# Kernel optimization log

Hardware: AMD Instinct MI355X
Metric: run time of the kernel (lower is better)

The kernel has to match this reference:

```python
"""One inference step of a hybrid diffusion / flow-matching backbone (1 trunk layer).

Layer (shared weights for context and latent streams):
  adaLN: (shift, scale, gate) x 3 from SiLU(cond) @ w_mod + b_mod; cond = c (latents) or c_ctx (context).
  x += 1/2 * gate1 * SwiGLU1(mod(rms(x)))                        (macaron half-step FFN)
  h  = mod(rms(x)); z = h @ w_in  -> [q | k | v | lru_x | lru_gate | merge gates]
     branch A: 2-D neighbourhood attention (8 heads x 64), min(8,ROWS) x 16 clamped window,
               learned per-head 2-D relative position bias; latent queries also see ALL context keys
               in one softmax; context queries attend densely to context keys only.
     branch B: Hawk RG-LRU (width 1024, 16 blocks), centred width-4 depthwise conv, one scan per
               direction with its own gates/decay, directions summed, times GeLU(lru_gate);
               latent scans start from the direction's final context state.
     merge: sigmoid(gA)*(A @ w_br_attn) + sigmoid(gB)*(B @ w_br_lru), then @ w_out.
  x += gate2 * merge_out
  x += 1/2 * gate3 * SwiGLU2(mod(rms(x)))
final RMSNorm on both streams.

Inputs: x_prompt (BATCH, SEQ, D_MODEL); x_sample (DEC_BATCH, DEC_SEQ, D_MODEL);
  cache_k, cache_v (DEC_BATCH, DEPTH, N_HEADS, PAST_LEN, HEAD_DIM); state_lru (DEC_BATCH, DEPTH, 2, D_LRU);
  c (DEC_BATCH, D_MODEL); c_ctx (D_MODEL,); then weights.
Returns (y_prompt (BATCH, SEQ, D_MODEL), y_sample (DEC_BATCH, DEC_SEQ, D_MODEL),
  new_cache_k (BATCH, DEPTH, N_HEADS, SEQ, HEAD_DIM), new_cache_v (same),
  new_state_lru (BATCH, DEPTH, 2, D_LRU)).
"""
import functools
import jax, jax.numpy as jnp
from jax import lax

D_MODEL = 1024
BATCH = 16
SEQ = 256
DEPTH = 1
DEC_BATCH = 8
DEC_SEQ = 1024
PAST_LEN = 256

GRID_W = 64
N_HEADS = 8
HEAD_DIM = 64
D_ATTN = N_HEADS * HEAD_DIM
WIN_H = 8
WIN_W = 16
D_LRU = 1024
LRU_BLOCKS = 16
LRU_BLOCK = D_LRU // LRU_BLOCKS
CONV_W = 4
LRU_C = 8.0
D_FF = 2816
N_MOD = 9
IN_WIDTH = 3 * D_ATTN + 2 * D_LRU + 2 * D_MODEL
EPS = 1e-6
NEG_INF = -1e30


def rmsnorm(x, g):
    x32 = x.astype(jnp.float32)
    y = x32 * lax.rsqrt(jnp.mean(x32 * x32, axis=-1, keepdims=True) + EPS)
    return (y * g.astype(jnp.float32)).astype(x.dtype)


def modulate(xn, shift, scale):
    return xn * (1 + scale[:, None, :]) + shift[:, None, :]


def swiglu(x, w_in, w_out):
    g, u = jnp.split(x @ w_in, 2, axis=-1)
    return (jax.nn.silu(g) * u) @ w_out


def in_projection(h, w_in):
    b, l, _ = h.shape
    z = h @ w_in
    cuts = [D_ATTN, 2 * D_ATTN, 3 * D_ATTN, 3 * D_ATTN + D_LRU, 3 * D_ATTN + 2 * D_LRU]
    q, k, v, xl, gl, gates = jnp.split(z, cuts, axis=-1)
    q = q.reshape(b, l, N_HEADS, HEAD_DIM)
    k = k.reshape(b, l, N_HEADS, HEAD_DIM)
    v = v.reshape(b, l, N_HEADS, HEAD_DIM)
    return q, k, v, xl, gl, gates


def context_attention(q, k, v):
    s = jnp.einsum('bqhd,bkhd->bhqk', q, k).astype(jnp.float32) * (HEAD_DIM ** -0.5)
    p = jax.nn.softmax(s, axis=-1).astype(v.dtype)
    o = jnp.einsum('bhqk,bkhd->bqhd', p, v)
    return o.reshape(q.shape[0], q.shape[1], D_ATTN)


def neighbourhood_attention(q, k, v, kc, vc, rpb):
    b, l, nh, dh = q.shape
    rows = l // GRID_W
    kh = min(WIN_H, rows)
    scale = HEAD_DIM ** -0.5
    qg = q.reshape(b, rows, GRID_W, nh, dh)
    kg = k.reshape(b, rows, GRID_W, nh, dh)
    vg = v.reshape(b, rows, GRID_W, nh, dh)
    r = jnp.arange(rows)
    row_start = jnp.clip(r - kh // 2, 0, rows - kh)
    key_rows = row_start[:, None] + jnp.arange(kh)[None, :]
    kb = kg[:, key_rows].reshape(b, rows, kh * GRID_W, nh, dh)
    vb = vg[:, key_rows].reshape(b, rows, kh * GRID_W, nh, dh)
    cols = jnp.arange(GRID_W)
    col_start = jnp.clip(cols - WIN_W // 2, 0, GRID_W - WIN_W)
    in_win = (cols[None, :] >= col_start[:, None]) & (cols[None, :] < col_start[:, None] + WIN_W)
    mask = jnp.broadcast_to(in_win[:, None, :], (GRID_W, kh, GRID_W)).reshape(GRID_W, kh * GRID_W)
    dr = key_rows - r[:, None] + (WIN_H - 1)
    dc = jnp.clip(cols[None, :] - cols[:, None], -(WIN_W - 1), WIN_W - 1) + (WIN_W - 1)
    bias = rpb[:, dr[:, None, :, None], dc[None, :, None, :]]
    bias = bias.reshape(nh, rows, GRID_W, kh * GRID_W).astype(jnp.float32)
    s_win = jnp.einsum('brqhd,brkhd->bhrqk', qg, kb).astype(jnp.float32) * scale + bias
    s_win = jnp.where(mask, s_win, NEG_INF)
    s_ctx = jnp.einsum('brqhd,bhkd->bhrqk', qg, kc).astype(jnp.float32) * scale
    p = jax.nn.softmax(jnp.concatenate([s_win, s_ctx], axis=-1), axis=-1).astype(v.dtype)
    nw = kh * GRID_W
    o = (jnp.einsum('bhrqk,brkhd->brqhd', p[..., :nw], vb)
         + jnp.einsum('bhrqk,bhkd->brqhd', p[..., nw:], vc))
    return o.reshape(b, l, D_ATTN)


def dwconv_centred(x, w, bias):
    l = x.shape[1]
    left = CONV_W // 2
    xp = jnp.pad(x, ((0, 0), (left, CONV_W - 1 - left), (0, 0)))
    out = bias
    for j in range(CONV_W):
        out = out + xp[:, j:j + l] * w[j]
    return out


def blockdiag(x, w):
    b, l, _ = x.shape
    xb = x.reshape(b, l, LRU_BLOCKS, LRU_BLOCK)
    return jnp.einsum('blnc,ncd->blnd', xb, w.astype(jnp.float32)).reshape(b, l, D_LRU)


def linear_scan(a, bterm, h0):
    def comb(e1, e2):
        a1, b1 = e1
        a2, b2 = e2
        return a1 * a2, a2 * b1 + b2
    a_cum, b_cum = lax.associative_scan(comb, (a, bterm), axis=1)
    return b_cum + a_cum * h0[:, None, :]


def rglru_direction(xc, wa, ba, wi, bi, lam, h0, reverse):
    xs = xc[:, ::-1] if reverse else xc
    r = jax.nn.sigmoid(blockdiag(xs, wa) + ba.astype(jnp.float32))
    i = jax.nn.sigmoid(blockdiag(xs, wi) + bi.astype(jnp.float32))
    log_a = -LRU_C * r * jax.nn.softplus(-lam.astype(jnp.float32))
    a = jnp.exp(log_a)
    bterm = jnp.sqrt(-jnp.expm1(2.0 * log_a)) * (i * xs)
    h = linear_scan(a, bterm, h0.astype(jnp.float32))
    h_final = h[:, -1]
    if reverse:
        h = h[:, ::-1]
    return h, h_final


def rglru_branch(xl, gl, p, h0_f, h0_b):
    xc = dwconv_centred(xl, p['conv_w'], p['conv_b']).astype(jnp.float32)
    hf, hf_T = rglru_direction(xc, p['lru_wa'][0], p['lru_ba'][0], p['lru_wi'][0], p['lru_bi'][0],
                               p['lru_lambda'][0], h0_f, False)
    hb, hb_T = rglru_direction(xc, p['lru_wa'][1], p['lru_ba'][1], p['lru_wi'][1], p['lru_bi'][1],
                               p['lru_lambda'][1], h0_b, True)
    y = ((hf + hb) * jax.nn.gelu(gl.astype(jnp.float32))).astype(xl.dtype)
    h_final = jnp.stack([hf_T, hb_T], axis=1).astype(xl.dtype)
    return y, h_final


def merge_branches(attn, lru, gates, p):
    g_attn, g_lru = jnp.split(gates, 2, axis=-1)
    m = (jax.nn.sigmoid(g_attn) * (attn @ p['w_br_attn'])
         + jax.nn.sigmoid(g_lru) * (lru @ p['w_br_lru']))
    return m @ p['w_out']


def context_mixer(h, p):
    q, k, v, xl, gl, gates = in_projection(h, p['w_in'])
    attn = context_attention(q, k, v)
    zero = jnp.zeros((h.shape[0], D_LRU), jnp.float32)
    lru, h_final = rglru_branch(xl, gl, p, zero, zero)
    out = merge_branches(attn, lru, gates, p)
    return out, (k.transpose(0, 2, 1, 3), v.transpose(0, 2, 1, 3), h_final)


def latent_mixer(h, p, kc, vc, h0):
    q, k, v, xl, gl, gates = in_projection(h, p['w_in'])
    attn = neighbourhood_attention(q, k, v, kc, vc, p['rpb'])
    lru, _ = rglru_branch(xl, gl, p, h0[:, 0], h0[:, 1])
    return merge_branches(attn, lru, gates, p), None


def apply_layer(x, cond, p, mixer):
    mods = jax.nn.silu(cond) @ p['w_mod'] + p['b_mod']
    s1, sc1, g1, s2, sc2, g2, s3, sc3, g3 = jnp.split(mods, N_MOD, axis=-1)
    h = modulate(rmsnorm(x, p['norm_g'][0]), s1, sc1)
    x = x + 0.5 * g1[:, None, :] * swiglu(h, p['ffn1_w_in'], p['ffn1_w_out'])
    h = modulate(rmsnorm(x, p['norm_g'][1]), s2, sc2)
    out, extras = mixer(h, p)
    x = x + g2[:, None, :] * out
    h = modulate(rmsnorm(x, p['norm_g'][2]), s3, sc3)
    x = x + 0.5 * g3[:, None, :] * swiglu(h, p['ffn2_w_in'], p['ffn2_w_out'])
    return x, extras


def setup_inputs(seed: int = 0) -> dict:
    key = jax.random.key(seed)
    ks = jax.random.split(key, 32)
    f32 = jnp.float32
    nrm = lambda k, shape, s: jax.random.normal(k, shape, f32) * s
    a0 = jax.random.uniform(ks[20], (DEPTH, 2, D_LRU), f32, 0.9, 0.999)
    return {
        'x_prompt': nrm(ks[0], (BATCH, SEQ, D_MODEL), 1.0),
        'x_sample': nrm(ks[1], (DEC_BATCH, DEC_SEQ, D_MODEL), 1.0),
        'cache_k': nrm(ks[2], (DEC_BATCH, DEPTH, N_HEADS, PAST_LEN, HEAD_DIM), 1.0),
        'cache_v': nrm(ks[3], (DEC_BATCH, DEPTH, N_HEADS, PAST_LEN, HEAD_DIM), 1.0),
        'state_lru': nrm(ks[4], (DEC_BATCH, DEPTH, 2, D_LRU), 0.5),
        'c': nrm(ks[5], (DEC_BATCH, D_MODEL), 1.0),
        'c_ctx': nrm(ks[6], (D_MODEL,), 1.0),
        'w_mod': nrm(ks[7], (DEPTH, D_MODEL, N_MOD * D_MODEL), 0.5 * D_MODEL ** -0.5),
        'b_mod': nrm(ks[8], (DEPTH, N_MOD * D_MODEL), 0.02),
        'norm_g': 1.0 + nrm(ks[9], (DEPTH, 3, D_MODEL), 0.02),
        'ffn1_w_in': nrm(ks[10], (DEPTH, D_MODEL, 2 * D_FF), D_MODEL ** -0.5),
        'ffn1_w_out': nrm(ks[11], (DEPTH, D_FF, D_MODEL), D_FF ** -0.5),
        'w_in': nrm(ks[12], (DEPTH, D_MODEL, IN_WIDTH), D_MODEL ** -0.5),
        'rpb': nrm(ks[13], (DEPTH, N_HEADS, 2 * WIN_H - 1, 2 * WIN_W - 1), 0.1),
        'conv_w': nrm(ks[14], (DEPTH, CONV_W, D_LRU), CONV_W ** -0.5),
        'conv_b': nrm(ks[15], (DEPTH, D_LRU), 0.02),
        'lru_wa': nrm(ks[16], (DEPTH, 2, LRU_BLOCKS, LRU_BLOCK, LRU_BLOCK), LRU_BLOCK ** -0.5),
        'lru_ba': nrm(ks[17], (DEPTH, 2, D_LRU), 0.02),
        'lru_wi': nrm(ks[18], (DEPTH, 2, LRU_BLOCKS, LRU_BLOCK, LRU_BLOCK), LRU_BLOCK ** -0.5),
        'lru_bi': nrm(ks[19], (DEPTH, 2, D_LRU), 0.02),
        'lru_lambda': jnp.log(a0) - jnp.log1p(-a0),
        'w_br_attn': nrm(ks[21], (DEPTH, D_ATTN, D_MODEL), D_ATTN ** -0.5),
        'w_br_lru': nrm(ks[22], (DEPTH, D_LRU, D_MODEL), D_LRU ** -0.5),
        'w_out': nrm(ks[23], (DEPTH, D_MODEL, D_MODEL), D_MODEL ** -0.5),
        'ffn2_w_in': nrm(ks[24], (DEPTH, D_MODEL, 2 * D_FF), D_MODEL ** -0.5),
        'ffn2_w_out': nrm(ks[25], (DEPTH, D_FF, D_MODEL), D_FF ** -0.5),
        'final_g': 1.0 + nrm(ks[26], (D_MODEL,), 0.02),
    }


def reference(x_prompt, x_sample, cache_k, cache_v, state_lru, c, c_ctx, w_mod, b_mod, norm_g,
              ffn1_w_in, ffn1_w_out, w_in, rpb, conv_w, conv_b, lru_wa, lru_ba, lru_wi, lru_bi,
              lru_lambda, w_br_attn, w_br_lru, w_out, ffn2_w_in, ffn2_w_out, final_g):
    yp = x_prompt
    ys = x_sample
    ks_, vs_, hs_ = [], [], []
    for l in range(DEPTH):
        p = {
            'w_mod': w_mod[l], 'b_mod': b_mod[l], 'norm_g': norm_g[l],
            'ffn1_w_in': ffn1_w_in[l], 'ffn1_w_out': ffn1_w_out[l], 'w_in': w_in[l], 'rpb': rpb[l],
            'conv_w': conv_w[l], 'conv_b': conv_b[l], 'lru_wa': lru_wa[l], 'lru_ba': lru_ba[l],
            'lru_wi': lru_wi[l], 'lru_bi': lru_bi[l], 'lru_lambda': lru_lambda[l],
            'w_br_attn': w_br_attn[l], 'w_br_lru': w_br_lru[l], 'w_out': w_out[l],
            'ffn2_w_in': ffn2_w_in[l], 'ffn2_w_out': ffn2_w_out[l],
        }
        yp, (k_l, v_l, h_l) = apply_layer(yp, c_ctx[None, :], p, context_mixer)
        ks_.append(k_l)
        vs_.append(v_l)
        hs_.append(h_l)
        mixer = functools.partial(latent_mixer, kc=cache_k[:, l], vc=cache_v[:, l], h0=state_lru[:, l])
        ys, _ = apply_layer(ys, c, p, mixer)
    y_prompt = rmsnorm(yp, final_g)
    y_sample = rmsnorm(ys, final_g)
    new_cache_k = jnp.stack(ks_, axis=1)
    new_cache_v = jnp.stack(vs_, axis=1)
    new_state_lru = jnp.stack(hs_, axis=1)
    return (y_prompt, y_sample, new_cache_k, new_cache_v, new_state_lru)
```

## Files before the change

kernel.hip:

```cpp
#include <hip/hip_runtime.h>
#include <cstdio>
#include <cstdint>

#ifndef MK_N_LAUNCHES
#define MK_N_LAUNCHES 1
#endif

namespace pg8 {
#define PG8_LAS __attribute__((address_space(3)))
typedef unsigned short bf16_t;
typedef short bf16x8 __attribute__((ext_vector_type(8)));
typedef float f32x4 __attribute__((ext_vector_type(4)));
typedef unsigned u32x4 __attribute__((ext_vector_type(4)));
constexpr int BM = 256, BK = 64, HALF = 128, HTB = HALF * BK * 2, STAGE_BYTES = 8 * HTB, NXCD = 8, WGM = 8;

__host__ __device__ __forceinline__ int lds_byte(int r, int c) { const int st = (r >> 4) * 2 + (c >> 5), rr = r & 15, cc = c & 31, ob = rr * 64 + cc * 2; return st * 1024 + (ob ^ (((ob >> 9) & 1) << 5)); }
__host__ __device__ __forceinline__ void stage_rc(int b, int& R, int& C) { const int st = b / 1024, sb = b % 1024, swz = sb ^ (((sb >> 9) & 1) << 5); R = (st >> 1) * 16 + swz / 64; C = (st & 1) * 32 + (swz % 64) / 2; }
__host__ __device__ __forceinline__ int perm32(int rho) { const int n = rho >> 4, i = rho & 15; return 8 * (i >> 2) + 4 * n + (i & 3); }

struct Unit { int pm, pn; };
struct Gemm { const bf16_t* A; const bf16_t* Bt; int M, N, K; };

struct StaticOrder {
    int nM, nN, nwg, G, c;
    __host__ __device__ void init(int M, int N, int G_, int c_) { nM = M / BM; nN = N / BM; nwg = nM * nN; G = G_; c = c_; }
    __host__ __device__ bool next(int i, Unit& u) const {
        const long L = (long)i * G + c; if (L >= nwg) return false;
        int wgid = (int)L; { const int q = nwg / NXCD, r = nwg % NXCD, xcd = wgid % NXCD, off = wgid / NXCD; wgid = (xcd < r ? xcd * (q + 1) : r * (q + 1) + (xcd - r) * q) + off; }
        const int nig = WGM * nN, gid = wgid / nig, fm = gid * WGM, gsz = (nM - fm) < WGM ? (nM - fm) : WGM;
        u.pm = fm + ((wgid % nig) % gsz); u.pn = (wgid % nig) / gsz; return true;
    }
    __device__ __forceinline__ void a_ready(const Unit&) const {}
    __device__ __forceinline__ void done(const Unit&) const {}
};

template <class Epi, class Sched, bool ALIGN_EPI = false, bool SP2 = false>
__device__ __forceinline__ void gemm_phase(PG8_LAS unsigned char* lds, const Gemm g, const Sched& S, const Epi& E) {
    const int tid = threadIdx.x, wid = __builtin_amdgcn_readfirstlane(tid >> 6), lane = tid & 63, wr = wid >> 2, wc = wid & 3, fr = lane & 15, fq = lane >> 4;
    const int K = g.K, nt = K / BK;
    unsigned voffA[2], voffB[2];
#pragma unroll
    for (int i = 0; i < 2; ++i) { int R, C; stage_rc(tid * 16 + i * 8192, R, C); const int Rb = Epi::PERM ? ((R & ~31) + perm32(R & 31)) : R;
        voffA[i] = (unsigned)(R * K + C) * 2u; voffB[i] = (unsigned)(Rb * K + C) * 2u; }
    const size_t kstep = (size_t)(BK * 2);
    const size_t hstep = (size_t)HALF * K * 2;
    const size_t tstep = 2 * hstep;
    const unsigned ldsw = (unsigned)wid * 1024u;
    const int aoff = lds_byte(wr * 64 + fr, fq * 8), boff = lds_byte(wc * 32 + fr, fq * 8);
#define PG8_SA(b, h) (((b) * 2 + (h)) * HTB)
#define PG8_SB(b, h) ((4 + (b) * 2 + (h)) * HTB)
#define PG8_STAGE(bufoff, gbase, voff) do { _Pragma("unroll") for (int _i = 0; _i < 2; ++_i) \
        __builtin_amdgcn_global_load_lds((const unsigned*)((const char*)(gbase) + (voff)[_i]), (PG8_LAS unsigned*)(lds + (bufoff) + ldsw + _i * 8192), 16, 0, 0); } while (0)
#define PG8_LDA(dst, b, h) do { _Pragma("unroll") for (int m = 0; m < 4; ++m) _Pragma("unroll") for (int k = 0; k < 2; ++k) dst[m][k] = *(const PG8_LAS bf16x8*)(lds + PG8_SA(b, h) + aoff + m * 2048 + k * 1024); } while (0)
#define PG8_LDB(dst, b, h) do { _Pragma("unroll") for (int n = 0; n < 2; ++n) _Pragma("unroll") for (int k = 0; k < 2; ++k) dst[n][k] = *(const PG8_LAS bf16x8*)(lds + PG8_SB(b, h) + boff + n * 2048 + k * 1024); } while (0)
#define PG8_MMA(ai, bj, At, Bt) do { __builtin_amdgcn_s_setprio(1); _Pragma("unroll") for (int m = 0; m < 4; ++m) _Pragma("unroll") for (int n = 0; n < 2; ++n) _Pragma("unroll") for (int k = 0; k < 2; ++k) \
        acc[ai][bj][m][n] = __builtin_amdgcn_mfma_f32_16x16x32_bf16(Bt[n][k], At[m][k], acc[ai][bj][m][n], 0, 0, 0); __builtin_amdgcn_s_setprio(0); } while (0)
#define PG8_WAIT_V(n) asm volatile("s_waitcnt vmcnt(" #n ")" ::: "memory")
#define PG8_WAIT_L(n) asm volatile("s_waitcnt lgkmcnt(" #n ")" ::: "memory")
#define PG8_BAR __builtin_amdgcn_s_barrier()
#define PG8_SCHED __builtin_amdgcn_sched_barrier(0)
    Unit cur, nxt; int ui = 0;
    if (!S.next(0, cur)) return;
    f32x4 acc[2][2][4][2];
#pragma unroll
    for (int a = 0; a < 2; ++a)
#pragma unroll
        for (int b = 0; b < 2; ++b)
#pragma unroll
            for (int m = 0; m < 4; ++m)
#pragma unroll
                for (int n = 0; n < 2; ++n) acc[a][b][m][n] = (f32x4){0.f, 0.f, 0.f, 0.f};
    bf16x8 At[4][2], B0[2][2], B1[2][2];
    const char* cA = (const char*)g.A + (size_t)cur.pm * tstep; const char* cB = (const char*)g.Bt + (size_t)cur.pn * tstep;
    S.a_ready(cur);
    if constexpr (SP2) {
        PG8_STAGE(PG8_SB(0, 0), cB, voffB); PG8_STAGE(PG8_SB(0, 1), cB + hstep, voffB); PG8_STAGE(PG8_SA(0, 0), cA, voffA); PG8_STAGE(PG8_SA(0, 1), cA + hstep, voffA);
        if (wr == 1) PG8_BAR;
        PG8_WAIT_V(2); PG8_BAR;
        PG8_STAGE(PG8_SB(1, 0), cB + kstep, voffB); PG8_STAGE(PG8_SA(1, 0), cA + kstep, voffA); PG8_STAGE(PG8_SB(1, 1), cB + hstep + kstep, voffB);
        PG8_WAIT_V(6); PG8_BAR;
    } else {
        PG8_STAGE(PG8_SB(0, 0), cB, voffB); PG8_STAGE(PG8_SA(0, 0), cA, voffA); PG8_STAGE(PG8_SB(0, 1), cB + hstep, voffB); PG8_STAGE(PG8_SA(0, 1), cA + hstep, voffA);
        if (wr == 1) PG8_BAR;
        PG8_WAIT_V(4); PG8_BAR;
        PG8_STAGE(PG8_SB(1, 0), cB + kstep, voffB); PG8_STAGE(PG8_SA(1, 0), cA + kstep, voffA); PG8_STAGE(PG8_SB(1, 1), cB + hstep + kstep, voffB);
        PG8_WAIT_V(6); PG8_BAR;
    }
    for (;;) {
        const bool has_next = S.next(ui + 1, nxt);
        const char* nA = has_next ? (const char*)g.A + (size_t)nxt.pm * tstep : cA; const char* nB = has_next ? (const char*)g.Bt + (size_t)nxt.pn * tstep : cB;
        for (int t = 0; t < nt; t += 2) {
            const bool last = (t == nt - 2);
            const char* a1 = cA + (size_t)(t + 1) * kstep;
            const char* a2 = last ? nA : cA + (size_t)(t + 2) * kstep; const char* b2 = last ? nB : cB + (size_t)(t + 2) * kstep;
            const char* a3 = a2 + kstep; const char* b3 = b2 + kstep;
            if (last && has_next) S.a_ready(nxt);
            if constexpr (SP2) {
            PG8_LDB(B0, 0, 0); PG8_LDB(B1, 0, 1); PG8_SCHED; PG8_LDA(At, 0, 0); PG8_STAGE(PG8_SA(1, 1), a1 + hstep, voffA);
            PG8_WAIT_V(8); PG8_WAIT_L(0); PG8_BAR; PG8_MMA(0, 0, At, B0); PG8_MMA(0, 1, At, B1); PG8_BAR; PG8_SCHED;
            PG8_LDA(At, 0, 1); PG8_STAGE(PG8_SB(0, 0), b2, voffB); PG8_STAGE(PG8_SB(0, 1), b2 + hstep, voffB); PG8_STAGE(PG8_SA(0, 0), a2, voffA);
            PG8_WAIT_V(8); PG8_WAIT_L(0); PG8_BAR; PG8_MMA(1, 0, At, B0); PG8_MMA(1, 1, At, B1); PG8_BAR; PG8_SCHED;
            PG8_LDB(B0, 1, 0); PG8_LDB(B1, 1, 1); PG8_SCHED; PG8_LDA(At, 1, 0); PG8_STAGE(PG8_SA(0, 1), a2 + hstep, voffA);
            PG8_WAIT_V(8); PG8_WAIT_L(0); PG8_BAR; PG8_MMA(0, 0, At, B0); PG8_MMA(0, 1, At, B1); PG8_BAR; PG8_SCHED;
            PG8_LDA(At, 1, 1); PG8_STAGE(PG8_SB(1, 0), b3, voffB); PG8_STAGE(PG8_SB(1, 1), b3 + hstep, voffB); PG8_STAGE(PG8_SA(1, 0), a3, voffA);
            PG8_WAIT_V(8); PG8_WAIT_L(0); PG8_BAR; PG8_MMA(1, 0, At, B0); PG8_MMA(1, 1, At, B1); PG8_BAR; PG8_SCHED;
            } else {
            PG8_LDB(B0, 0, 0); PG8_SCHED; PG8_LDA(At, 0, 0); PG8_STAGE(PG8_SA(1, 1), a1 + hstep, voffA);
            PG8_WAIT_L(8); PG8_BAR; PG8_WAIT_L(0); PG8_MMA(0, 0, At, B0); PG8_BAR; PG8_SCHED;
            PG8_LDB(B1, 0, 1); PG8_STAGE(PG8_SB(0, 0), b2, voffB);
            PG8_BAR; PG8_WAIT_L(0); PG8_MMA(0, 1, At, B1); PG8_BAR;
            PG8_LDA(At, 0, 1); PG8_STAGE(PG8_SA(0, 0), a2, voffA);
            PG8_BAR; PG8_WAIT_L(0); PG8_MMA(1, 0, At, B0); PG8_BAR; PG8_SCHED;
            PG8_STAGE(PG8_SB(0, 1), b2 + hstep, voffB);
            PG8_WAIT_V(6); PG8_BAR; PG8_MMA(1, 1, At, B1); PG8_BAR;
            PG8_LDB(B0, 1, 0); PG8_SCHED; PG8_LDA(At, 1, 0); PG8_STAGE(PG8_SA(0, 1), a2 + hstep, voffA);
            PG8_WAIT_L(8); PG8_BAR; PG8_WAIT_L(0); PG8_MMA(0, 0, At, B0); PG8_BAR; PG8_SCHED;
            PG8_LDB(B1, 1, 1); PG8_STAGE(PG8_SB(1, 0), b3, voffB);
            PG8_BAR; PG8_WAIT_L(0); PG8_MMA(0, 1, At, B1); PG8_BAR;
            PG8_LDA(At, 1, 1); PG8_STAGE(PG8_SA(1, 0), a3, voffA);
            PG8_BAR; PG8_WAIT_L(0); PG8_MMA(1, 0, At, B0); PG8_BAR; PG8_SCHED;
            PG8_STAGE(PG8_SB(1, 1), b3 + hstep, voffB);
            PG8_WAIT_V(6); PG8_BAR; PG8_MMA(1, 1, At, B1); PG8_BAR;
            }
        }
        if constexpr (ALIGN_EPI) { if (wr == 0) PG8_BAR; }
        E(acc, cur, wr, wc, fr, fq); S.done(cur);
        if (!has_next) break;
#pragma unroll
        for (int a = 0; a < 2; ++a)
#pragma unroll
            for (int b = 0; b < 2; ++b)
#pragma unroll
                for (int m = 0; m < 4; ++m)
#pragma unroll
                    for (int n = 0; n < 2; ++n) acc[a][b][m][n] = (f32x4){0.f, 0.f, 0.f, 0.f};
        cur = nxt; cA = nA; cB = nB; ++ui;
        if constexpr (ALIGN_EPI) { if (wr == 1) PG8_BAR; }
    }
    PG8_WAIT_V(0);
    if constexpr (!ALIGN_EPI) { if (wr == 0) PG8_BAR; }
    PG8_BAR;
#undef PG8_SA
#undef PG8_SB
#undef PG8_STAGE
#undef PG8_LDA
#undef PG8_LDB
#undef PG8_MMA
#undef PG8_WAIT_V
#undef PG8_WAIT_L
#undef PG8_BAR
#undef PG8_SCHED
}
}

constexpr int NWAVES = 8;
constexpr int DM = 1024, NCTXB = 16, TCTX = 256, NLATB = 8, TLAT = 1024;
constexpr int MCTX = NCTXB * TCTX  , MLAT = NLATB * TLAT  , MROWS = MCTX + MLAT  ;
constexpr int DFF = 2816, NFF = 2 * DFF  , INW = 5632, DATT = 512, DLRU = 1024, NMODC = 9 * DM  ;
constexpr float EPS = 1e-6f;
constexpr float LOG2E = 1.4426950408889634f;
constexpr float QSCALE = 0.125f * LOG2E;
constexpr int NPH = 14;

constexpr size_t MiB = 1u << 20, HMiB = 1u << 19;
constexpr size_t WS_CTL = 0, CTL_ZERO_BYTES = 1 * MiB;
constexpr size_t WS_MODS = HMiB;
constexpr size_t WS_BT = 2 * MiB;
constexpr size_t WS_W1IN = 4 * MiB, WS_W1OUT = 15 * MiB, WS_WIN = 20 * MiB + HMiB, WS_WBA = 31 * MiB + HMiB, WS_WBL = 32 * MiB + HMiB,
                 WS_WOUT = 34 * MiB + HMiB, WS_W2IN = 36 * MiB + HMiB, WS_W2OUT = 47 * MiB + HMiB, WS_WL = 53 * MiB, WS_CK = 54 * MiB, WS_CVT = 56 * MiB;
constexpr size_t WS_H = 58 * MiB;
constexpr size_t WS_ACT = 82 * MiB;
constexpr size_t WS_Q = 82 * MiB, WS_K = 94 * MiB, WS_VT = 106 * MiB, WS_XL = 118 * MiB, WS_GG = 142 * MiB, WS_SGA = 166 * MiB, WS_SGB = 190 * MiB;
constexpr size_t WS_AO = 214 * MiB, WS_LO = 226 * MiB, WS_END = 250 * MiB;
static_assert(WS_SGA - WS_GG == WS_GG - WS_XL && WS_SGB - WS_SGA == WS_GG - WS_XL, "xl/gg/sga/sgb equally spaced");
constexpr size_t VT_LAT_OFF = (size_t)NCTXB * 8 * 64 * TCTX;
constexpr int CW_TMO = 0, CW_BAR = 4096;

constexpr size_t OUT_Y = 0, OUT_CK = (size_t)MROWS * DM, OUT_CV = OUT_CK + (size_t)NCTXB * 8 * TCTX * 64, OUT_ST = OUT_CV + (size_t)NCTXB * 8 * TCTX * 64;

constexpr int RING_OFF = 0, RING_BYTES = 131072;
constexpr int LDSCTL_OFF = RING_BYTES, MISC_OFF = LDSCTL_OFF + 320;
constexpr int LDS_BYTES = 147456;

#define GAS __attribute__((address_space(1)))
#define LAS __attribute__((address_space(3)))
typedef unsigned short bf16;
typedef unsigned v4u __attribute__((ext_vector_type(4)));
typedef unsigned v2u __attribute__((ext_vector_type(2)));
typedef float f32x4 __attribute__((ext_vector_type(4)));
typedef float f32x16 __attribute__((ext_vector_type(16)));
typedef short bf16x8 __attribute__((ext_vector_type(8)));
typedef short s16x4 __attribute__((ext_vector_type(4)));
typedef GAS unsigned gu32;
#define RLX_AGENT __ATOMIC_RELAXED, __HIP_MEMORY_SCOPE_AGENT
#define LDS_WAIT() asm volatile("s_waitcnt lgkmcnt(0)" ::: "memory")
#define VM_WAIT() asm volatile("s_waitcnt vmcnt(0)" ::: "memory")
typedef float f32x2_t __attribute__((ext_vector_type(2))); typedef __bf16 bf16x2_t __attribute__((ext_vector_type(2)));
__device__ __forceinline__ unsigned pk2(float lo, float hi) { f32x2_t v = {lo, hi}; bf16x2_t b = __builtin_convertvector(v, bf16x2_t); return __builtin_bit_cast(unsigned, b); }
__device__ __forceinline__ bf16 f2bf(float f) { return (bf16)(pk2(f, 0.f) & 0xffffu); }
__device__ __forceinline__ float bf2f(bf16 b) { return __builtin_bit_cast(float, (unsigned)b << 16); }
__device__ __forceinline__ float bflo(unsigned u) { return __builtin_bit_cast(float, u << 16); }
__device__ __forceinline__ float bfhi(unsigned u) { return __builtin_bit_cast(float, u & 0xffff0000u); }
__device__ __forceinline__ float fast_sigmoid(float x) { return __builtin_amdgcn_rcpf(1.f + __builtin_amdgcn_exp2f(-LOG2E * x)); }
__device__ __forceinline__ float silu_f(float x) { return x * fast_sigmoid(x); }
__device__ __forceinline__ float gelu_tanh_f(float x) { const float u = 0.7978845608028654f * (x + 0.044715f * x * x * x); return x * fast_sigmoid(2.f * u); }
__device__ __forceinline__ int crow(int r, int hi) { return (r & 3) + 8 * (r >> 2) + 4 * hi; }
__device__ __forceinline__ float wave_sum(float v) {
#pragma unroll
    for (int o = 1; o < 64; o <<= 1) v += __shfl_xor(v, o);
    return v;
}

#define XB_TMO      128
#define XB_XCNT(j)  (256  + 64 * (j))
#define XB_XSUB(j)  (1280 + 64 * (j))
#define XB_XGEN(j)  (2304 + 64 * (j))
#define XB_TOP      3328
#define XB_TOPGEN   3392
#define XCD_BAR_WORDS 3456
#define XB_SPIN_CAP (1u << 18)
__device__ __forceinline__ unsigned xb_ld(unsigned* p)              { return __hip_atomic_load(p, __ATOMIC_RELAXED, __HIP_MEMORY_SCOPE_AGENT); }
__device__ __forceinline__ unsigned xb_add(unsigned* p, unsigned v) { return __hip_atomic_fetch_add(p, v, __ATOMIC_RELAXED, __HIP_MEMORY_SCOPE_AGENT); }
__device__ __forceinline__ unsigned xb_xcc_id() { return (unsigned)__builtin_amdgcn_s_getreg((3 << 11) | 20) & 0xFu; }
#define XB_SPIN(cond, bar) do { unsigned _sp = 0; while (cond) { __builtin_amdgcn_s_sleep(1); \
    if ((++_sp & 255u) == 0u) { if (xb_ld(&(bar)[XB_TMO])) break; if (_sp > XB_SPIN_CAP) { atomicAdd(&(bar)[XB_TMO], 1u); break; } } } } while (0)
struct XcdBarrier { unsigned* bar; unsigned x; volatile LAS unsigned* st; };
__device__ __forceinline__ XcdBarrier xcd_barrier_post(unsigned* bar, volatile LAS unsigned* st) {
    XcdBarrier b; b.bar = bar; b.x = xb_xcc_id(); b.st = st;
    if (threadIdx.x == 0) (void)xb_add(&bar[XB_XCNT(b.x)], 1u);
    return b;
}
__device__ __forceinline__ void xcd_barrier_complete(unsigned* bar, unsigned x, unsigned& nloc, unsigned& nx) {
    const unsigned G = gridDim.x * gridDim.y * gridDim.z;
    unsigned sum, cnt, mine, sp = 0u;
    for (;;) {
        sum = 0u; cnt = 0u; mine = 0u;
#pragma unroll
        for (unsigned j = 0; j < 16; ++j) { const unsigned c = xb_ld(&bar[XB_XCNT(j)]); sum += c; cnt += (c > 0u) ? 1u : 0u; mine = (j == x) ? c : mine; }
        if (sum == G) break;
        __builtin_amdgcn_s_sleep(1);
        if ((++sp & 255u) == 0u) { if (xb_ld(&bar[XB_TMO])) break; if (sp > XB_SPIN_CAP) { atomicAdd(&bar[XB_TMO], 1u); break; } }
    }
    nloc = mine > 0u ? mine : 1u; nx = cnt > 0u ? cnt : 1u;
}
__device__ __forceinline__ void xcd_barrier(const XcdBarrier& b) {
    asm volatile("s_waitcnt vmcnt(0)" ::: "memory");
    __syncthreads();
    if (threadIdx.x == 0) {
        unsigned* bar = b.bar;
        __builtin_amdgcn_s_waitcnt(0);
        unsigned nloc = b.st[0], nx = b.st[1];
        if (nloc == 0u) { xcd_barrier_complete(bar, b.x, nloc, nx); b.st[0] = nloc; b.st[1] = nx; }
        const unsigned old = xb_add(&bar[XB_XSUB(b.x)], 1u);
        const unsigned gen = old / nloc;
        if (old + 1u == (gen + 1u) * nloc) {
            __builtin_amdgcn_fence(__ATOMIC_RELEASE, "agent");
            asm volatile("s_waitcnt vmcnt(0)" ::: "memory");
            const unsigned og = xb_add(&bar[XB_TOP], 1u);
            const unsigned tg = og / nx;
            if (og + 1u == (tg + 1u) * nx) xb_add(&bar[XB_TOPGEN], 1u);
            else XB_SPIN(xb_ld(&bar[XB_TOPGEN]) == tg, bar);
            __builtin_amdgcn_fence(__ATOMIC_ACQUIRE, "agent");
            xb_add(&bar[XB_XGEN(b.x)], 1u);
            asm volatile("s_waitcnt vmcnt(0)" ::: "memory");
        } else {
            XB_SPIN(xb_ld(&bar[XB_XGEN(b.x)]) == gen, bar);
            __builtin_amdgcn_fence(__ATOMIC_ACQUIRE, "agent");
            asm volatile("s_waitcnt vmcnt(0)" ::: "memory");
        }
    }
    __syncthreads();
}

struct Args { const float* in[27]; float* out; unsigned char* ws; int ph_lo, ph_hi, li, pad; };
struct Frame {
    LAS unsigned char* lds;
    int tid, lane, wave, G;
    unsigned char* ws; float* out;
};
enum { I_XP = 0, I_XS, I_CACHE_K, I_CACHE_V, I_STATE, I_C, I_CCTX, I_WMOD, I_BMOD, I_NORMG, I_F1IN, I_F1OUT, I_WIN, I_RPB, I_CONVW, I_CONVB, I_LRUWA, I_LRUBA, I_LRUWI, I_LRUBI, I_LRULAM,
       I_WBRA, I_WBRL, I_WOUT, I_F2IN, I_F2OUT, I_FINALG };
#define WSB(F, off) ((bf16*)((F).ws + (off)))
#define WSF(F, off) ((float*)((F).ws + (off)))

using pg8::Unit;
__device__ __forceinline__ int unit_modrow(int pm) { return pm < 16 ? 8 : ((pm - 16) >> 2); }

struct EpiSwiglu {
    static constexpr bool PERM = true, AFTER_DRAIN = false;
    bf16* O;
    __device__ __forceinline__ void operator()(const f32x4 (&acc)[2][2][4][2], const Unit& u, int wr, int wc, int fr, int fq) const {
        const int row0 = u.pm * 256 + wr * 64 + fr, col0 = u.pn * 128 + wc * 32 + 8 * fq;
#pragma unroll
        for (int ai = 0; ai < 2; ++ai)
#pragma unroll
            for (int m = 0; m < 4; ++m) {
                const f32x4 g0 = acc[ai][0][m][0], g1 = acc[ai][0][m][1], u0 = acc[ai][1][m][0], u1 = acc[ai][1][m][1];
                v4u w;
                w.x = pk2(silu_f(g0[0]) * u0[0], silu_f(g0[1]) * u0[1]); w.y = pk2(silu_f(g0[2]) * u0[2], silu_f(g0[3]) * u0[3]);
                w.z = pk2(silu_f(g1[0]) * u1[0], silu_f(g1[1]) * u1[1]); w.w = pk2(silu_f(g1[2]) * u1[2], silu_f(g1[3]) * u1[3]);
                *(v4u*)(O + (size_t)(row0 + ai * 128 + m * 16) * DFF + col0) = w;
            }
    }
};
struct EpiResid {
    static constexpr bool PERM = false, AFTER_DRAIN = false;
    const float* base_ctx; const float* base_lat; float* out; const float* gate; float coef;
    __device__ __forceinline__ void operator()(const f32x4 (&acc)[2][2][4][2], const Unit& u, int wr, int wc, int fr, int fq) const {
        const int rl0 = wr * 64 + fr, col0 = u.pn * 256 + wc * 32 + 4 * fq;
        const float* bp = (u.pm < 16 ? base_ctx + (size_t)u.pm * 256 * DM : base_lat + (size_t)(u.pm - 16) * 256 * DM) + col0;
        float* op = out + (size_t)u.pm * 256 * DM + col0;
        const float* gp = gate + (size_t)unit_modrow(u.pm) * NMODC + col0;
        f32x4 gv[2][2];
#pragma unroll
        for (int bj = 0; bj < 2; ++bj)
#pragma unroll
            for (int n = 0; n < 2; ++n) gv[bj][n] = *(const f32x4*)(gp + bj * 128 + n * 16) * coef;
#pragma unroll
        for (int ai = 0; ai < 2; ++ai)
#pragma unroll
            for (int m = 0; m < 4; ++m) { const size_t ro = (size_t)(rl0 + ai * 128 + m * 16) * DM;
#pragma unroll
                for (int bj = 0; bj < 2; ++bj)
#pragma unroll
                    for (int n = 0; n < 2; ++n) { const f32x4 b = *(const f32x4*)(bp + ro + bj * 128 + n * 16); *(f32x4*)(op + ro + bj * 128 + n * 16) = b + gv[bj][n] * acc[ai][bj][m][n]; } }
    }
};
struct EpiInProj {
    static constexpr bool PERM = true, AFTER_DRAIN = false;
    bf16 *q  , *vT, *xl  ; float *ock  ;
    __device__ __forceinline__ void operator()(const f32x4 (&acc)[2][2][4][2], const Unit& u, int wr, int wc, int fr, int fq) const {
        const int pn = u.pn, pm = u.pm;
        const int rl0 = wr * 64 + fr, lc0 = wc * 32 + 8 * fq;
        if (pn < 4) {
            const bool isq = pn < 2; const float sc = isq ? QSCALE : 1.f;
            bf16* dst = q + (isq ? (size_t)0 : (size_t)(WS_K - WS_Q) / 2) + (size_t)pm * 256 * DATT + (pn & 1) * 256 + lc0;
#pragma unroll
            for (int ai = 0; ai < 2; ++ai)
#pragma unroll
                for (int m = 0; m < 4; ++m) { const int rl = rl0 + ai * 128 + m * 16;
#pragma unroll
                    for (int bj = 0; bj < 2; ++bj) { const f32x4 v0 = acc[ai][bj][m][0] * sc, v1 = acc[ai][bj][m][1] * sc;
                        v4u w; w.x = pk2(v0[0], v0[1]); w.y = pk2(v0[2], v0[3]); w.z = pk2(v1[0], v1[1]); w.w = pk2(v1[2], v1[3]);
                        *(v4u*)(dst + (size_t)rl * DATT + bj * 128) = w;
                        if (!isq && pm < 16) { const int c = (pn & 1) * 256 + bj * 128 + lc0, hh = c >> 6, d = c & 63;
                            float* o = ock + (((size_t)pm * 8 + hh) * 256 + rl) * 64 + d; *(f32x4*)o = v0; *(f32x4*)(o + 4) = v1; } } }
        } else if (pn < 6) {
            int T, t0; bf16* vb;
            if (pm < 16) { T = TCTX; t0 = 0; vb = vT + (size_t)pm * 8 * 64 * TCTX; }
            else { const int lr = (pm - 16) * 256; T = TLAT; t0 = lr & 1023; vb = vT + VT_LAT_OFF + (size_t)(lr >> 10) * 8 * 64 * TLAT; }
#pragma unroll
            for (int ai = 0; ai < 2; ++ai)
#pragma unroll
                for (int m = 0; m < 4; ++m) { const int rl = rl0 + ai * 128 + m * 16;
#pragma unroll
                    for (int bj = 0; bj < 2; ++bj) { const f32x4 v0 = acc[ai][bj][m][0], v1 = acc[ai][bj][m][1];
                        const int c = (pn & 1) * 256 + bj * 128 + lc0;
                        bf16* p = vb + (size_t)c * T + t0 + rl;
                        p[0] = f2bf(v0[0]); p[(size_t)T] = f2bf(v0[1]); p[(size_t)2 * T] = f2bf(v0[2]); p[(size_t)3 * T] = f2bf(v0[3]);
                        p[(size_t)4 * T] = f2bf(v1[0]); p[(size_t)5 * T] = f2bf(v1[1]); p[(size_t)6 * T] = f2bf(v1[2]); p[(size_t)7 * T] = f2bf(v1[3]);
                        if (pm < 16) { const int hh = c >> 6, d = c & 63;
                            float* o = ock + (OUT_CV - OUT_CK) + (((size_t)pm * 8 + hh) * 256 + rl) * 64 + d; *(f32x4*)o = v0; *(f32x4*)(o + 4) = v1; } } }
        } else {
            const int grp = (pn - 6) >> 2;
            bf16* dst = xl + (size_t)grp * ((WS_GG - WS_XL) / 2) + (size_t)pm * 256 * DM + ((pn - 6) & 3) * 256 + lc0;
#pragma unroll
            for (int ai = 0; ai < 2; ++ai)
#pragma unroll
                for (int m = 0; m < 4; ++m) { const int rl = rl0 + ai * 128 + m * 16;
#pragma unroll
                    for (int bj = 0; bj < 2; ++bj) { f32x4 v0 = acc[ai][bj][m][0], v1 = acc[ai][bj][m][1];
                        if (grp == 1) {
#pragma unroll
                            for (int e = 0; e < 4; ++e) { v0[e] = gelu_tanh_f(v0[e]); v1[e] = gelu_tanh_f(v1[e]); }
                        } else if (grp >= 2) {
#pragma unroll
                            for (int e = 0; e < 4; ++e) { v0[e] = fast_sigmoid(v0[e]); v1[e] = fast_sigmoid(v1[e]); }
                        }
                        v4u w; w.x = pk2(v0[0], v0[1]); w.y = pk2(v0[2], v0[3]); w.z = pk2(v1[0], v1[1]); w.w = pk2(v1[2], v1[3]);
                        *(v4u*)(dst + (size_t)rl * DM + bj * 128) = w; } }
        }
    }
};
template <bool ADD> struct EpiMerge {
    static constexpr bool PERM = true, AFTER_DRAIN = false;
    const bf16* sg; bf16* mb;
    __device__ __forceinline__ void operator()(const f32x4 (&acc)[2][2][4][2], const Unit& u, int wr, int wc, int fr, int fq) const {
        const int row0 = u.pm * 256 + wr * 64 + fr, col0 = u.pn * 256 + wc * 32 + 8 * fq;
#pragma unroll
        for (int ai = 0; ai < 2; ++ai)
#pragma unroll
            for (int m = 0; m < 4; ++m)
#pragma unroll
                for (int bj = 0; bj < 2; ++bj) {
                    const size_t off = (size_t)(row0 + ai * 128 + m * 16) * DM + col0 + bj * 128;
                    const v4u s = *(const v4u*)(sg + off);
                    const f32x4 a0 = acc[ai][bj][m][0], a1 = acc[ai][bj][m][1];
                    float r[8] = {bflo(s.x) * a0[0], bfhi(s.x) * a0[1], bflo(s.y) * a0[2], bfhi(s.y) * a0[3], bflo(s.z) * a1[0], bfhi(s.z) * a1[1], bflo(s.w) * a1[2], bfhi(s.w) * a1[3]};
                    if (ADD) { const v4u o = *(const v4u*)(mb + off);
                        r[0] += bflo(o.x); r[1] += bfhi(o.x); r[2] += bflo(o.y); r[3] += bfhi(o.y); r[4] += bflo(o.z); r[5] += bfhi(o.z); r[6] += bflo(o.w); r[7] += bfhi(o.w); }
                    v4u w; w.x = pk2(r[0], r[1]); w.y = pk2(r[2], r[3]); w.z = pk2(r[4], r[5]); w.w = pk2(r[6], r[7]);
                    *(v4u*)(mb + off) = w;
                }
    }
};

__device__ __forceinline__ void p0_transpose_item(const float* W, int K, int N, bf16* WT, int ldt, int swiglu_perm, LAS float* scr, int item, int lane) {
    const int nblk = N / 32, kb = item / nblk, nb = item % nblk, k0 = 64 * kb, n0 = 32 * nb;
    int drow0 = n0;
    if (swiglu_perm) { const int half = N >> 1, isu = n0 >= half ? 1 : 0, j0 = n0 - isu * half; drow0 = (j0 >> 7) * 256 + isu * 128 + (j0 & 127); }
#pragma unroll 8
    for (int i = 0; i < 32; ++i) { const int kk = 2 * i + (lane >> 5); scr[kk * 33 + (lane & 31)] = W[(size_t)(k0 + kk) * N + n0 + (lane & 31)]; }
    LDS_WAIT(); asm volatile("" ::: "memory");
    const int c = lane & 7;
#pragma unroll
    for (int j = 0; j < 4; ++j) { const int n = (lane >> 3) + 8 * j; const LAS float* s = scr + (8 * c) * 33 + n;
        v4u o; o.x = pk2(s[0 * 33], s[1 * 33]); o.y = pk2(s[2 * 33], s[3 * 33]); o.z = pk2(s[4 * 33], s[5 * 33]); o.w = pk2(s[6 * 33], s[7 * 33]);
        *(GAS v4u*)(WT + (size_t)(drow0 + n) * ldt + k0 + 8 * c) = o; }
    LDS_WAIT(); asm volatile("" ::: "memory");
}
__device__ __forceinline__ void p0_mods_item(const float* c, const float* cctx, const float* w_mod, const float* b_mod, float* mods, LAS float* scr, int item, int lane) {
    const int cg = item >> 3, kc = item & 7, n = cg * 64 + lane, k0 = kc * 128;
#pragma unroll
    for (int r = 0; r < 9; ++r)
#pragma unroll
        for (int hf = 0; hf < 2; ++hf) { const int kk = lane + 64 * hf; const float cv = (r < 8) ? c[r * DM + k0 + kk] : cctx[k0 + kk]; scr[r * 128 + kk] = silu_f(cv); }
    LDS_WAIT(); asm volatile("" ::: "memory");
    float acc[9];
#pragma unroll
    for (int r = 0; r < 9; ++r) acc[r] = 0.f;
    const float* wp = w_mod + (size_t)k0 * NMODC + n;
#pragma unroll 4
    for (int kk = 0; kk < 128; kk += 4) {
        const float w0 = wp[(size_t)(kk + 0) * NMODC], w1 = wp[(size_t)(kk + 1) * NMODC], w2 = wp[(size_t)(kk + 2) * NMODC], w3 = wp[(size_t)(kk + 3) * NMODC];
#pragma unroll
        for (int r = 0; r < 9; ++r) { const f32x4 s = *(const LAS f32x4*)(scr + r * 128 + kk); acc[r] += s[0] * w0 + s[1] * w1 + s[2] * w2 + s[3] * w3; }
    }
    const float bm = (kc == 0) ? b_mod[n] : 0.f;
#pragma unroll
    for (int r = 0; r < 9; ++r) __hip_atomic_fetch_add(mods + (size_t)r * NMODC + n, acc[r] + bm, __ATOMIC_RELAXED, __HIP_MEMORY_SCOPE_AGENT);
    LDS_WAIT(); asm volatile("" ::: "memory");
}
__device__ __forceinline__ void p0_prep(const Frame& F, const Args& A) {
    LAS float* scr = (LAS float*)(F.lds + RING_OFF + F.wave * 16384);
    const int gw = blockIdx.x * NWAVES + F.wave, NGW = F.G * NWAVES, lane = F.lane;
    constexpr int N_MODS = 144 * 8;
    constexpr int N_FIN = (DM / 64) * (NFF / 32), N_FOUT = (DFF / 64) * (DM / 32), N_WIN = (DM / 64) * (INW / 32), N_WBA = (DATT / 64) * (DM / 32), N_WBL = (DLRU / 64) * (DM / 32), N_WOUT = (DM / 64) * (DM / 32);
    constexpr int N_WL = 2 * 2 * 16 * 2;
    constexpr int N_CVT = 64 * 8;
    constexpr int N_CK = 512;
    constexpr int N_BT = 8 * 15 * 4;
    constexpr int NITEMS = N_MODS + 2 * N_FIN + 2 * N_FOUT + N_WIN + N_WBA + N_WBL + N_WOUT + N_WL + N_CVT + N_CK + N_BT;
    for (int it = gw; it < NITEMS; it += NGW) {
        int r = it;
        if (r < N_MODS) { p0_mods_item(A.in[I_C], A.in[I_CCTX], A.in[I_WMOD], A.in[I_BMOD], WSF(F, WS_MODS), scr, r, lane); continue; } r -= N_MODS;
        if (r < N_FIN) { p0_transpose_item(A.in[I_F1IN], DM, NFF, WSB(F, WS_W1IN), DM, 1, scr, r, lane); continue; } r -= N_FIN;
        if (r < N_FIN) { p0_transpose_item(A.in[I_F2IN], DM, NFF, WSB(F, WS_W2IN), DM, 1, scr, r, lane); continue; } r -= N_FIN;
        if (r < N_WIN) { p0_transpose_item(A.in[I_WIN], DM, INW, WSB(F, WS_WIN), DM, 0, scr, r, lane); continue; } r -= N_WIN;
        if (r < N_FOUT) { p0_transpose_item(A.in[I_F1OUT], DFF, DM, WSB(F, WS_W1OUT), DFF, 0, scr, r, lane); continue; } r -= N_FOUT;
        if (r < N_FOUT) { p0_transpose_item(A.in[I_F2OUT], DFF, DM, WSB(F, WS_W2OUT), DFF, 0, scr, r, lane); continue; } r -= N_FOUT;
        if (r < N_WBA) { p0_transpose_item(A.in[I_WBRA], DATT, DM, WSB(F, WS_WBA), DATT, 0, scr, r, lane); continue; } r -= N_WBA;
        if (r < N_WBL) { p0_transpose_item(A.in[I_WBRL], DLRU, DM, WSB(F, WS_WBL), DLRU, 0, scr, r, lane); continue; } r -= N_WBL;
        if (r < N_WOUT) { p0_transpose_item(A.in[I_WOUT], DM, DM, WSB(F, WS_WOUT), DM, 0, scr, r, lane); continue; } r -= N_WOUT;
        if (r < N_WL) {
            const int blk = r >> 1, sub = r & 1, mat = blk >> 5, dn = blk & 31;
            const float* src = (mat == 0 ? A.in[I_LRUWA] : A.in[I_LRUWI]) + (size_t)dn * 4096;
            bf16* dst = WSB(F, WS_WL) + ((size_t)((dn >> 4) * 2 + mat) * 16 + (dn & 15)) * 4096;
            p0_transpose_item(src, 64, 64, dst, 64, 0, scr, sub, lane); continue; } r -= N_WL;
        if (r < N_CVT) { const int bh = r >> 3, sub = r & 7;
            p0_transpose_item(A.in[I_CACHE_V] + (size_t)bh * 256 * 64, 256, 64, WSB(F, WS_CVT) + (size_t)bh * 64 * 256, 256, 0, scr, sub, lane); continue; } r -= N_CVT;
        if (r < N_CK) { const float* ck = A.in[I_CACHE_K]; bf16* CK = WSB(F, WS_CK);
#pragma unroll
            for (int i = 0; i < 4; ++i) { const size_t idx = (size_t)r * 2048 + i * 512 + lane * 8; const f32x4 a = *(const f32x4*)(ck + idx), b = *(const f32x4*)(ck + idx + 4);
                v4u w; w.x = pk2(a[0], a[1]); w.y = pk2(a[2], a[3]); w.z = pk2(b[0], b[1]); w.w = pk2(b[2], b[3]); *(v4u*)(CK + idx) = w; }
            continue; } r -= N_CK;
        {
            const float* rpb = A.in[I_RPB]; float* BT = WSF(F, WS_BT);
            const int kt = r & 1, qt = (r >> 1) & 1, hd = r >> 2;
            const int qc = qt * 32 + (lane & 31), hh = lane >> 5;
            const int cs = min(max(qc - 8, 0), 48);
#pragma unroll
            for (int reg = 0; reg < 16; ++reg) { const int kcol = kt * 32 + crow(reg, hh);
                const bool inw = (kcol >= cs) && (kcol < cs + 16);
                const int dc = min(max(kcol - qc, -15), 15) + 15;
                BT[((size_t)r * 16 + reg) * 64 + lane] = inw ? rpb[(size_t)hd * 31 + dc] * LOG2E : -1e30f; }
        }
    }
}

template <int MODE> __device__ __forceinline__ void norm_phase(const Frame& F, const float* xctx, const float* xlat, const float* g, int ni, bf16* H, float* Y) {
    const int gw = blockIdx.x * NWAVES + F.wave, NGW = F.G * NWAVES, lane = F.lane;
    const float* mods = WSF(F, WS_MODS);
    for (int m = gw; m < MROWS; m += NGW) {
        const float* xrow = (m < MCTX) ? xctx + (size_t)m * DM : xlat + (size_t)(m - MCTX) * DM;
        const f32x4* xr = (const f32x4*)xrow + lane;
        f32x4 v[4]; float s = 0.f;
#pragma unroll
        for (int j = 0; j < 4; ++j) { v[j] = xr[64 * j]; s += (v[j][0] * v[j][0] + v[j][1] * v[j][1]) + (v[j][2] * v[j][2] + v[j][3] * v[j][3]); }
        const float rstd = 1.0f / sqrtf(wave_sum(s) * (1.f / DM) + EPS);
        if (MODE == 0) {
            const int mr = (m < MCTX) ? 8 : ((m - MCTX) >> 10);
            const float* sh = mods + (size_t)mr * NMODC + (3 * ni) * DM; const float* sc = sh + DM;
            unsigned long long* o8 = (unsigned long long*)(H + (size_t)m * DM) + lane;
#pragma unroll
            for (int j = 0; j < 4; ++j) { const int col = 4 * lane + 256 * j;
                const f32x4 gv = *(const f32x4*)(g + col), sv = *(const f32x4*)(sc + col), hv = *(const f32x4*)(sh + col);
                const f32x4 y = v[j] * rstd * gv * (sv + 1.0f) + hv;
                o8[64 * j] = (unsigned long long)pk2(y[0], y[1]) | ((unsigned long long)pk2(y[2], y[3]) << 32); }
        } else {
            f32x4* yr = (f32x4*)(Y + (size_t)m * DM) + lane;
#pragma unroll
            for (int j = 0; j < 4; ++j) { const int col = 4 * lane + 256 * j; const f32x4 gv = *(const f32x4*)(g + col); yr[64 * j] = v[j] * rstd * gv; }
        }
    }
}

__device__ __forceinline__ void conv_phase(const Frame& F, const float* conv_w, const float* conv_b) {
    const bf16* XL = WSB(F, WS_XL); bf16* XC = WSB(F, WS_H);
    const size_t nthreads = (size_t)F.G * NWAVES * 64, t0 = (size_t)blockIdx.x * NWAVES * 64 + F.tid;
    for (size_t it = t0; it < (size_t)MROWS * 128; it += nthreads) {
        const int row = (int)(it >> 7), cg = (int)(it & 127), c0 = cg * 8;
        int t, T; if (row < MCTX) { t = row & 255; T = TCTX; } else { t = (row - MCTX) & 1023; T = TLAT; }
        float acc[8];
        { const f32x4 b0 = *(const f32x4*)(conv_b + c0), b1 = *(const f32x4*)(conv_b + c0 + 4);
          acc[0] = b0[0]; acc[1] = b0[1]; acc[2] = b0[2]; acc[3] = b0[3]; acc[4] = b1[0]; acc[5] = b1[1]; acc[6] = b1[2]; acc[7] = b1[3]; }
#pragma unroll
        for (int j = 0; j < 4; ++j) { const int tt = t - 2 + j;
            if (tt >= 0 && tt < T) {
                const v4u x = *(const v4u*)(XL + (size_t)(row - 2 + j) * DM + c0);
                const f32x4 w0 = *(const f32x4*)(conv_w + j * DLRU + c0), w1 = *(const f32x4*)(conv_w + j * DLRU + c0 + 4);
                acc[0] += bflo(x.x) * w0[0]; acc[1] += bfhi(x.x) * w0[1]; acc[2] += bflo(x.y) * w0[2]; acc[3] += bfhi(x.y) * w0[3];
                acc[4] += bflo(x.z) * w1[0]; acc[5] += bfhi(x.z) * w1[1]; acc[6] += bflo(x.w) * w1[2]; acc[7] += bfhi(x.w) * w1[3]; } }
        v4u w; w.x = pk2(acc[0], acc[1]); w.y = pk2(acc[2], acc[3]); w.z = pk2(acc[4], acc[5]); w.w = pk2(acc[6], acc[7]);
        *(v4u*)(XC + (size_t)row * DM + c0) = w;
    }
}

#define MFMA16(a, b, c) __builtin_amdgcn_mfma_f32_16x16x32_bf16((a), (b), (c), 0, 0, 0)
#define MFMA32(a, b, c) __builtin_amdgcn_mfma_f32_32x32x16_bf16((a), (b), (c), 0, 0, 0)
#define LRU_GATE(pa, pi, xcv, kd, A_, B_) do { const float r_ = fast_sigmoid(pa), i_ = fast_sigmoid(pi); A_ = __builtin_amdgcn_exp2f(r_ * (kd)); \
    B_ = __builtin_amdgcn_sqrtf(fmaxf(1.f - A_ * A_, 0.f)) * (i_ * (xcv)); } while (0)
__device__ __forceinline__ void lru_unit(const Frame& F, const Args& A, int s, int n, int g, int lane) {
    const int d16 = lane & 15, q4 = lane >> 4;
    const int T = (s < 16) ? TCTX : TLAT, CL = T >> 2, NTL = CL >> 2;
    const int rb = (s < 16) ? s * TCTX : MCTX + (s - 16) * TLAT;
    const int ch = 64 * n + 16 * g + d16;
    const int qa = d16 >> 2, sa = d16 & 3;
    const bf16* xa = WSB(F, WS_H) + (size_t)(rb + qa * CL + sa) * DM + 64 * n + 8 * q4;
    const bf16* wb = WSB(F, WS_WL) + ((size_t)n * 64 + 16 * g + d16) * 64 + 8 * q4;
    bf16x8 Bid[2];
#pragma unroll
    for (int ks = 0; ks < 2; ++ks)
#pragma unroll
        for (int j = 0; j < 8; ++j) Bid[ks][j] = (32 * ks + 8 * q4 + j == 16 * g + d16) ? (short)0x3F80 : (short)0;
    const float baf = A.in[I_LRUBA][ch], bif = A.in[I_LRUBI][ch], bab = A.in[I_LRUBA][DLRU + ch], bib = A.in[I_LRUBI][DLRU + ch];
    const float kdf = -8.f * LOG2E * log1pf(expf(-A.in[I_LRULAM][ch])), kdb = -8.f * LOG2E * log1pf(expf(-A.in[I_LRULAM][DLRU + ch]));
    float h0f = 0.f, h0b = 0.f;
    if (s >= 16) { h0f = A.in[I_STATE][(size_t)((s - 16) * 2 + 0) * DLRU + ch]; h0b = A.in[I_STATE][(size_t)((s - 16) * 2 + 1) * DLRU + ch]; }
    const f32x4 z4 = {0.f, 0.f, 0.f, 0.f};
    float Hf, Hb;
    {
        bf16x8 Baf[2], Bif[2], Bab[2], Bib[2];
#pragma unroll
        for (int ks = 0; ks < 2; ++ks) { Baf[ks] = *(const bf16x8*)(wb + (size_t)(0 * 16) * 4096 + 32 * ks); Bif[ks] = *(const bf16x8*)(wb + (size_t)(1 * 16) * 4096 + 32 * ks);
            Bab[ks] = *(const bf16x8*)(wb + (size_t)(2 * 16) * 4096 + 32 * ks); Bib[ks] = *(const bf16x8*)(wb + (size_t)(3 * 16) * 4096 + 32 * ks); }
        float Pf = 1.f, Qf = 0.f, Pb = 1.f, Qb = 0.f;
        for (int j = 0; j < NTL; ++j) {
            const bf16x8 a0 = *(const bf16x8*)(xa + (size_t)(4 * j) * DM), a1 = *(const bf16x8*)(xa + (size_t)(4 * j) * DM + 32);
            f32x4 caf = MFMA16(a0, Baf[0], z4), cif = MFMA16(a0, Bif[0], z4), cab = MFMA16(a0, Bab[0], z4), cib = MFMA16(a0, Bib[0], z4), cx = MFMA16(a0, Bid[0], z4);
            caf = MFMA16(a1, Baf[1], caf); cif = MFMA16(a1, Bif[1], cif); cab = MFMA16(a1, Bab[1], cab); cib = MFMA16(a1, Bib[1], cib); cx = MFMA16(a1, Bid[1], cx);
#pragma unroll
            for (int r = 0; r < 4; ++r) { float a, b;
                LRU_GATE(caf[r] + baf, cif[r] + bif, cx[r], kdf, a, b); Qf = a * Qf + b; Pf *= a;
                LRU_GATE(cab[r] + bab, cib[r] + bib, cx[r], kdb, a, b); Qb = Qb + Pb * b; Pb *= a; }
        }
        { float h = h0f; Hf = h;
#pragma unroll
          for (int c = 0; c < 4; ++c) { const float p = __shfl(Pf, d16 + 16 * c), qq = __shfl(Qf, d16 + 16 * c); if (c == q4) Hf = h; h = p * h + qq; } }
        { float h = h0b; Hb = h;
#pragma unroll
          for (int c = 3; c >= 0; --c) { const float p = __shfl(Pb, d16 + 16 * c), qq = __shfl(Qb, d16 + 16 * c); if (c == q4) Hb = h; h = p * h + qq; } }
    }
    bf16* lo = WSB(F, WS_LO) + (size_t)(rb + q4 * CL) * DM + ch;
    const bf16* gg = WSB(F, WS_GG) + (size_t)(rb + q4 * CL) * DM + ch;
    {
        bf16x8 Ba[2], Bi[2];
#pragma unroll
        for (int ks = 0; ks < 2; ++ks) { Ba[ks] = *(const bf16x8*)(wb + (size_t)(0 * 16) * 4096 + 32 * ks); Bi[ks] = *(const bf16x8*)(wb + (size_t)(1 * 16) * 4096 + 32 * ks); }
        float h = Hf;
        for (int j = 0; j < NTL; ++j) {
            const bf16x8 a0 = *(const bf16x8*)(xa + (size_t)(4 * j) * DM), a1 = *(const bf16x8*)(xa + (size_t)(4 * j) * DM + 32);
            f32x4 ca = MFMA16(a0, Ba[0], z4), ci = MFMA16(a0, Bi[0], z4), cx = MFMA16(a0, Bid[0], z4);
            ca = MFMA16(a1, Ba[1], ca); ci = MFMA16(a1, Bi[1], ci); cx = MFMA16(a1, Bid[1], cx);
#pragma unroll
            for (int r = 0; r < 4; ++r) { float a, b; LRU_GATE(ca[r] + baf, ci[r] + bif, cx[r], kdf, a, b); h = a * h + b; lo[(size_t)(4 * j + r) * DM] = f2bf(h); }
        }
        if (s < 16 && q4 == 3) F.out[OUT_ST + (size_t)(s * 2 + 0) * DLRU + ch] = h;
    }
    {
        bf16x8 Ba[2], Bi[2];
#pragma unroll
        for (int ks = 0; ks < 2; ++ks) { Ba[ks] = *(const bf16x8*)(wb + (size_t)(2 * 16) * 4096 + 32 * ks); Bi[ks] = *(const bf16x8*)(wb + (size_t)(3 * 16) * 4096 + 32 * ks); }
        float h = Hb;
        for (int j = NTL - 1; j >= 0; --j) {
            const bf16x8 a0 = *(const bf16x8*)(xa + (size_t)(4 * j) * DM), a1 = *(const bf16x8*)(xa + (size_t)(4 * j) * DM + 32);
            f32x4 ca = MFMA16(a0, Ba[0], z4), ci = MFMA16(a0, Bi[0], z4), cx = MFMA16(a0, Bid[0], z4);
            ca = MFMA16(a1, Ba[1], ca); ci = MFMA16(a1, Bi[1], ci); cx = MFMA16(a1, Bid[1], cx);
#pragma unroll
            for (int r = 3; r >= 0; --r) { float a, b; LRU_GATE(ca[r] + bab, ci[r] + bib, cx[r], kdb, a, b); h = a * h + b;
                const size_t o = (size_t)(4 * j + r) * DM; const float y = (bf2f(lo[o]) + h) * bf2f(gg[o]); lo[o] = f2bf(y); }
        }
        if (s < 16 && q4 == 0) F.out[OUT_ST + (size_t)(s * 2 + 1) * DLRU + ch] = h;
    }
}

#define ATT_TILE(Kp, kpitch, VTp, vpitch, biasp) do { \
    f32x16 s_; \
    if (biasp) { _Pragma("unroll") for (int i_ = 0; i_ < 16; ++i_) s_[i_] = (biasp)[i_ * 64 + lane]; } \
    else { _Pragma("unroll") for (int i_ = 0; i_ < 16; ++i_) s_[i_] = 0.f; } \
    _Pragma("unroll") for (int ks_ = 0; ks_ < 4; ++ks_) { const bf16x8 kf_ = *(const bf16x8*)((Kp) + (size_t)r32 * (kpitch) + 16 * ks_ + 8 * hh); s_ = MFMA32(kf_, qf[ks_], s_); } \
    float tm_ = fmaxf(fmaxf(s_[0], s_[1]), fmaxf(s_[2], s_[3])); \
    _Pragma("unroll") for (int i_ = 4; i_ < 16; i_ += 4) tm_ = fmaxf(tm_, fmaxf(fmaxf(s_[i_], s_[i_ + 1]), fmaxf(s_[i_ + 2], s_[i_ + 3]))); \
    tm_ = fmaxf(tm_, __shfl_xor(tm_, 32)); \
    const float mn_ = fmaxf(mrun, tm_); const float al_ = __builtin_amdgcn_exp2f(mrun - mn_); mrun = mn_; \
    float ps_ = 0.f; \
    _Pragma("unroll") for (int i_ = 0; i_ < 16; ++i_) { s_[i_] = __builtin_amdgcn_exp2f(s_[i_] - mn_); ps_ += s_[i_]; } \
    lrun = lrun * al_ + ps_; \
    _Pragma("unroll") for (int i_ = 0; i_ < 16; ++i_) { o0[i_] *= al_; o1[i_] *= al_; } \
    v4u pa_, pb_; \
    pa_.x = pk2(s_[0], s_[1]); pa_.y = pk2(s_[2], s_[3]); pa_.z = pk2(s_[4], s_[5]); pa_.w = pk2(s_[6], s_[7]); \
    pb_.x = pk2(s_[8], s_[9]); pb_.y = pk2(s_[10], s_[11]); pb_.z = pk2(s_[12], s_[13]); pb_.w = pk2(s_[14], s_[15]); \
    const bf16x8 p0_ = __builtin_bit_cast(bf16x8, pa_), p1_ = __builtin_bit_cast(bf16x8, pb_); \
    { const bf16* vp_ = (VTp) + (size_t)r32 * (vpitch) + 4 * hh; \
      s16x4 l0_ = *(const s16x4*)vp_, h0_ = *(const s16x4*)(vp_ + 8), l1_ = *(const s16x4*)(vp_ + 16), h1_ = *(const s16x4*)(vp_ + 24); \
      o0 = MFMA32(__builtin_shufflevector(l0_, h0_, 0, 1, 2, 3, 4, 5, 6, 7), p0_, o0); \
      o0 = MFMA32(__builtin_shufflevector(l1_, h1_, 0, 1, 2, 3, 4, 5, 6, 7), p1_, o0); \
      const bf16* vq_ = vp_ + (size_t)32 * (vpitch); \
      s16x4 l2_ = *(const s16x4*)vq_, h2_ = *(const s16x4*)(vq_ + 8), l3_ = *(const s16x4*)(vq_ + 16), h3_ = *(const s16x4*)(vq_ + 24); \
      o1 = MFMA32(__builtin_shufflevector(l2_, h2_, 0, 1, 2, 3, 4, 5, 6, 7), p0_, o1); \
      o1 = MFMA32(__builtin_shufflevector(l3_, h3_, 0, 1, 2, 3, 4, 5, 6, 7), p1_, o1); } \
} while (0)

__device__ __forceinline__ void attn_unit(const Frame& F, int type, int b, int h, int qt, int lane) {
    const int r32 = lane & 31, hh = lane >> 5;
    const int qrow = (type == 0) ? b * TCTX + qt * 32 + r32 : MCTX + b * TLAT + qt * 32 + r32;
    bf16x8 qf[4];
#pragma unroll
    for (int ks = 0; ks < 4; ++ks) qf[ks] = *(const bf16x8*)(WSB(F, WS_Q) + (size_t)qrow * DATT + h * 64 + 16 * ks + 8 * hh);
    f32x16 o0, o1;
#pragma unroll
    for (int i = 0; i < 16; ++i) { o0[i] = 0.f; o1[i] = 0.f; }
    float mrun = -1e30f, lrun = 0.f;
    const float* nobias = nullptr;
    if (type == 0) {
        const bf16* Kb = WSB(F, WS_K) + (size_t)(b * TCTX) * DATT + h * 64;
        const bf16* Vb = WSB(F, WS_VT) + (size_t)(b * 8 + h) * 64 * TCTX;
        for (int kt = 0; kt < 8; ++kt) ATT_TILE(Kb + (size_t)(kt * 32) * DATT, DATT, Vb + kt * 32, TCTX, nobias);
    } else {
        const bf16* Kc = WSB(F, WS_CK) + (size_t)(b * 8 + h) * 256 * 64;
        const bf16* Vc = WSB(F, WS_CVT) + (size_t)(b * 8 + h) * 64 * 256;
        for (int kt = 0; kt < 8; ++kt) ATT_TILE(Kc + (size_t)(kt * 32) * 64, 64, Vc + kt * 32, 256, nobias);
        const int r = qt >> 1, qh = qt & 1, rs = min(max(r - 4, 0), 8);
        const bf16* Kb = WSB(F, WS_K) + (size_t)(MCTX + b * TLAT) * DATT + h * 64;
        const bf16* Vb = WSB(F, WS_VT) + VT_LAT_OFF + (size_t)(b * 8 + h) * 64 * TLAT;
        const float* BT = WSF(F, WS_BT);
        for (int kk = 0; kk < 16; ++kk) { const int kr = rs + (kk >> 1), kc = kk & 1, tok = kr * 64 + kc * 32;
            const float* bp = BT + ((size_t)(((h * 15 + (kr - r + 7)) * 2 + qh) * 2 + kc)) * 1024;
            ATT_TILE(Kb + (size_t)tok * DATT, DATT, Vb + tok, TLAT, bp); }
    }
    const float lt = lrun + __shfl_xor(lrun, 32);
    const float inv = 1.f / lt;
    bf16* op = WSB(F, WS_AO) + (size_t)qrow * DATT + h * 64 + 4 * hh;
#pragma unroll
    for (int g4 = 0; g4 < 4; ++g4) {
        v2u w0, w1;
        w0.x = pk2(o0[4 * g4] * inv, o0[4 * g4 + 1] * inv); w0.y = pk2(o0[4 * g4 + 2] * inv, o0[4 * g4 + 3] * inv);
        w1.x = pk2(o1[4 * g4] * inv, o1[4 * g4 + 1] * inv); w1.y = pk2(o1[4 * g4 + 2] * inv, o1[4 * g4 + 3] * inv);
        *(v2u*)(op + 8 * g4) = w0; *(v2u*)(op + 32 + 8 * g4) = w1;
    }
}

__device__ __forceinline__ void mixing_phase(const Frame& F, const Args& A) {
    const int lane = F.lane, wave = F.wave;
    constexpr int N_LRU_LONG = 8 * 64, N_LRU_SHORT = 16 * 64, N_NA = 8 * 8 * 32, N_CA = 16 * 8 * 8;
    if (wave < 2) {
        for (int u = blockIdx.x * 2 + wave; u < N_LRU_LONG; u += F.G * 2) { const int s = 16 + (u >> 6), ng = u & 63; lru_unit(F, A, s, ng >> 2, ng & 3, lane); }
    } else {
        const int slot = blockIdx.x * 6 + (wave - 2), nslot = F.G * 6;
        for (int u = slot; u < N_LRU_SHORT + N_NA + N_CA; u += nslot) {
            int r = u;
            if (r < N_LRU_SHORT) { const int s = r >> 6, ng = r & 63; lru_unit(F, A, s, ng >> 2, ng & 3, lane); continue; } r -= N_LRU_SHORT;
            if (r < N_NA) { attn_unit(F, 1, r >> 8, (r >> 5) & 7, r & 31, lane); continue; } r -= N_NA;
            attn_unit(F, 0, r >> 6, (r >> 3) & 7, r & 7, lane);
        }
    }
}

__global__ void __launch_bounds__(NWAVES * 64, 2) hybrid_fwd(Args args) {
    extern __shared__ __attribute__((aligned(16))) unsigned char lds[];
    Frame F;
    F.lds = (LAS unsigned char*)lds;
    F.tid = threadIdx.x; F.lane = F.tid & 63; F.wave = __builtin_amdgcn_readfirstlane(F.tid >> 6); F.G = gridDim.x;
    F.ws = args.ws; F.out = args.out;
    for (int u = F.tid; u < (LDS_BYTES - LDSCTL_OFF) / 4; u += NWAVES * 64) ((LAS unsigned*)(F.lds + LDSCTL_OFF))[u] = 0u;
    __syncthreads();
    volatile LAS unsigned* MISC = (volatile LAS unsigned*)(F.lds + MISC_OFF);
    XcdBarrier bar; bar.bar = (unsigned*)(F.ws + WS_CTL) + CW_BAR; bar.x = 0; bar.st = nullptr;
    const bool use_bar = (args.ph_hi - args.ph_lo) > 1;
    if (use_bar) bar = xcd_barrier_post((unsigned*)(F.ws + WS_CTL) + CW_BAR, MISC + 8);
    const int lo = args.ph_lo, hi = args.ph_hi;
#define IN(k) (lo <= (k) && (k) < hi)
#define SEAM(k) do { if ((k) + 1 < hi) xcd_barrier(bar); } while (0)
    float* const xres = F.out + OUT_Y;
    float* const xres_lat = xres + (size_t)MCTX * DM;

    if (IN(0)) { p0_prep(F, args); SEAM(0); }
    if (IN(1)) { norm_phase<0>(F, args.in[I_XP], args.in[I_XS], args.in[I_NORMG], 0, WSB(F, WS_H), nullptr); SEAM(1); }
    if (IN(2)) {
        pg8::Gemm g{WSB(F, WS_H), WSB(F, WS_W1IN), MROWS, NFF, DM}; pg8::StaticOrder S; S.init(MROWS, NFF, F.G, (int)blockIdx.x);
        EpiSwiglu E{WSB(F, WS_ACT)};
        pg8::gemm_phase<EpiSwiglu, pg8::StaticOrder, true, true>(F.lds + RING_OFF, g, S, E); SEAM(2); }
    if (IN(3)) {
        pg8::Gemm g{WSB(F, WS_ACT), WSB(F, WS_W1OUT), MROWS, DM, DFF}; pg8::StaticOrder S; S.init(MROWS, DM, F.G, (int)blockIdx.x);
        EpiResid E{args.in[I_XP], args.in[I_XS], xres, WSF(F, WS_MODS) + 2 * DM, 0.5f};
        pg8::gemm_phase<EpiResid, pg8::StaticOrder, true, true>(F.lds + RING_OFF, g, S, E); SEAM(3); }
    if (IN(4)) { norm_phase<0>(F, xres, xres_lat, args.in[I_NORMG] + DM, 1, WSB(F, WS_H), nullptr); SEAM(4); }
    if (IN(5)) {
        pg8::Gemm g{WSB(F, WS_H), WSB(F, WS_WIN), MROWS, INW, DM}; pg8::StaticOrder S; S.init(MROWS, INW, F.G, (int)blockIdx.x);
        EpiInProj E{WSB(F, WS_Q), WSB(F, WS_VT), WSB(F, WS_XL), F.out + OUT_CK};
        pg8::gemm_phase<EpiInProj, pg8::StaticOrder, true, true>(F.lds + RING_OFF, g, S, E); SEAM(5); }
    if (IN(6)) { conv_phase(F, args.in[I_CONVW], args.in[I_CONVB]); SEAM(6); }
    if (IN(7)) { mixing_phase(F, args); SEAM(7); }
    if (IN(8)) {
        pg8::StaticOrder S; S.init(MROWS, DM, F.G, (int)blockIdx.x);
        { pg8::Gemm g{WSB(F, WS_AO), WSB(F, WS_WBA), MROWS, DM, DATT}; EpiMerge<false> E{WSB(F, WS_SGA), WSB(F, WS_H)};
          pg8::gemm_phase<EpiMerge<false>, pg8::StaticOrder, true, true>(F.lds + RING_OFF, g, S, E); }
        { pg8::Gemm g{WSB(F, WS_LO), WSB(F, WS_WBL), MROWS, DM, DLRU}; EpiMerge<true> E{WSB(F, WS_SGB), WSB(F, WS_H)};
          pg8::gemm_phase<EpiMerge<true>, pg8::StaticOrder, true, true>(F.lds + RING_OFF, g, S, E); }
        SEAM(8); }
    if (IN(9)) {
        pg8::Gemm g{WSB(F, WS_H), WSB(F, WS_WOUT), MROWS, DM, DM}; pg8::StaticOrder S; S.init(MROWS, DM, F.G, (int)blockIdx.x);
        EpiResid E{xres, xres_lat, xres, WSF(F, WS_MODS) + 5 * DM, 1.0f};
        pg8::gemm_phase<EpiResid, pg8::StaticOrder, true, true>(F.lds + RING_OFF, g, S, E); SEAM(9); }
    if (IN(10)) { norm_phase<0>(F, xres, xres_lat, args.in[I_NORMG] + 2 * DM, 2, WSB(F, WS_H), nullptr); SEAM(10); }
    if (IN(11)) {
        pg8::Gemm g{WSB(F, WS_H), WSB(F, WS_W2IN), MROWS, NFF, DM}; pg8::StaticOrder S; S.init(MROWS, NFF, F.G, (int)blockIdx.x);
        EpiSwiglu E{WSB(F, WS_ACT)};
        pg8::gemm_phase<EpiSwiglu, pg8::StaticOrder, true, true>(F.lds + RING_OFF, g, S, E); SEAM(11); }
    if (IN(12)) {
        pg8::Gemm g{WSB(F, WS_ACT), WSB(F, WS_W2OUT), MROWS, DM, DFF}; pg8::StaticOrder S; S.init(MROWS, DM, F.G, (int)blockIdx.x);
        EpiResid E{xres, xres_lat, xres, WSF(F, WS_MODS) + 8 * DM, 0.5f};
        pg8::gemm_phase<EpiResid, pg8::StaticOrder, true, true>(F.lds + RING_OFF, g, S, E); SEAM(12); }
    if (IN(13)) { norm_phase<1>(F, xres, xres_lat, args.in[I_FINALG], 0, nullptr, xres); }
#undef IN
#undef SEAM
}

extern "C" void kernel_launch(void* const* d_in, const int* in_sizes, int n_in, void* d_out, int out_size, void* d_ws, size_t ws_size, hipStream_t stream) {
    static int grid = 0;
    if (grid == 0) {
        if (n_in != 27 || ws_size < WS_END) { fprintf(stderr, "kernel_launch: unexpected inputs (n_in %d, ws %zu)\n", n_in, ws_size); grid = -1; return; }
        int dev = 0, cus = 0, per_cu = 0;
        if (hipGetDevice(&dev) != hipSuccess || hipDeviceGetAttribute(&cus, hipDeviceAttributeMultiprocessorCount, dev) != hipSuccess) { grid = -1; return; }
        if (hipFuncSetAttribute((const void*)hybrid_fwd, hipFuncAttributeMaxDynamicSharedMemorySize, LDS_BYTES) != hipSuccess) { fprintf(stderr, "kernel_launch: hipFuncSetAttribute failed\n"); grid = -1; return; }
        if (hipOccupancyMaxActiveBlocksPerMultiprocessor(&per_cu, (const void*)hybrid_fwd, NWAVES * 64, LDS_BYTES) != hipSuccess || per_cu < 1)
            fprintf(stderr, "kernel_launch: note: occupancy query reports %d workgroups per CU\n", per_cu);
        (void)hipGetLastError();
        grid = cus;
    }
    if (grid < 0) return;
    if (hipMemsetAsync((char*)d_ws + WS_CTL, 0, CTL_ZERO_BYTES, stream) != hipSuccess) { fprintf(stderr, "kernel_launch: memset failed\n"); return; }
    Args a{};
    for (int i = 0; i < 27; ++i) a.in[i] = (const float*)d_in[i];
    a.out = (float*)d_out; a.ws = (unsigned char*)d_ws;
    constexpr int NL = MK_N_LAUNCHES;
    for (int li = 0; li < NL; ++li) {
        a.ph_lo = (NL == 1) ? 0 : li; a.ph_hi = (NL == 1) ? NPH : li + 1; a.li = 0;
        hipLaunchKernelGGL(hybrid_fwd, dim3(grid), dim3(NWAVES * 64), LDS_BYTES, stream, a);
        const hipError_t le = hipPeekAtLastError();
        if (le != hipSuccess) { fprintf(stderr, "kernel_launch: launch %d failed: %s\n", li, hipGetErrorName(le)); break; }
    }
}
```

Measured before the change: 1.208 ms.

## Restructure mixing phase: split LRU scans across waves, workgroup attention, batched norms

Splits each RG-LRU channel group scan across several waves. Per-wave chunk carries are exchanged through LDS with epoch-flag spin waits, and gate coefficients are stashed in LDS as fp16 pairs so the reverse and forward passes run without recomputing the MFMA projections. Attention moves to whole-workgroup units with double-buffered K/V tiles, and norm_phase processes six rows per wave with batched shuffle reductions. The change also adds probe macros for repeated phases and variant switches, plus a padding item in the bias-table prep. It trades a serial per-wave scan for more parallelism, at the cost of fp16 rounding of gates, LDS spin synchronisation, and a silent early return when the grid is not a multiple of eight.

```diff
diff --git a/kernel.hip b/kernel.hip
--- a/kernel.hip
+++ b/kernel.hip
@@ -441,7 +441,7 @@
     for (int r = 0; r < 9; ++r) __hip_atomic_fetch_add(mods + (size_t)r * NMODC + n, acc[r] + bm, __ATOMIC_RELAXED, __HIP_MEMORY_SCOPE_AGENT);
     LDS_WAIT(); asm volatile("" ::: "memory");
 }
-__device__ __forceinline__ void p0_prep(const Frame& F, const Args& A) {
+__device__ __forceinline__ void p0_prep(const Frame& F, const Args& A, bool do_mods) {
     LAS float* scr = (LAS float*)(F.lds + RING_OFF + F.wave * 16384);
     const int gw = blockIdx.x * NWAVES + F.wave, NGW = F.G * NWAVES, lane = F.lane;
     constexpr int N_MODS = 144 * 8;
@@ -449,11 +449,11 @@
     constexpr int N_WL = 2 * 2 * 16 * 2;
     constexpr int N_CVT = 64 * 8;
     constexpr int N_CK = 512;
-    constexpr int N_BT = 8 * 15 * 4;
+    constexpr int N_BT = 8 * 15 * 4 + 1;
     constexpr int NITEMS = N_MODS + 2 * N_FIN + 2 * N_FOUT + N_WIN + N_WBA + N_WBL + N_WOUT + N_WL + N_CVT + N_CK + N_BT;
     for (int it = gw; it < NITEMS; it += NGW) {
         int r = it;
-        if (r < N_MODS) { p0_mods_item(A.in[I_C], A.in[I_CCTX], A.in[I_WMOD], A.in[I_BMOD], WSF(F, WS_MODS), scr, r, lane); continue; } r -= N_MODS;
+        if (r < N_MODS) { if (do_mods) p0_mods_item(A.in[I_C], A.in[I_CCTX], A.in[I_WMOD], A.in[I_BMOD], WSF(F, WS_MODS), scr, r, lane); continue; } r -= N_MODS;
         if (r < N_FIN) { p0_transpose_item(A.in[I_F1IN], DM, NFF, WSB(F, WS_W1IN), DM, 1, scr, r, lane); continue; } r -= N_FIN;
         if (r < N_FIN) { p0_transpose_item(A.in[I_F2IN], DM, NFF, WSB(F, WS_W2IN), DM, 1, scr, r, lane); continue; } r -= N_FIN;
         if (r < N_WIN) { p0_transpose_item(A.in[I_WIN], DM, INW, WSB(F, WS_WIN), DM, 0, scr, r, lane); continue; } r -= N_WIN;
@@ -483,7 +483,7 @@
             for (int reg = 0; reg < 16; ++reg) { const int kcol = kt * 32 + crow(reg, hh);
                 const bool inw = (kcol >= cs) && (kcol < cs + 16);
                 const int dc = min(max(kcol - qc, -15), 15) + 15;
-                BT[((size_t)r * 16 + reg) * 64 + lane] = inw ? rpb[(size_t)hd * 31 + dc] * LOG2E : -1e30f; }
+                BT[((size_t)r * 16 + reg) * 64 + lane] = (r >= 480) ? 0.f : (inw ? rpb[(size_t)(hd < 120 ? hd : 0) * 31 + dc] * LOG2E : -1e30f); }
         }
     }
 }
@@ -491,26 +491,50 @@
 template <int MODE> __device__ __forceinline__ void norm_phase(const Frame& F, const float* xctx, const float* xlat, const float* g, int ni, bf16* H, float* Y) {
     const int gw = blockIdx.x * NWAVES + F.wave, NGW = F.G * NWAVES, lane = F.lane;
     const float* mods = WSF(F, WS_MODS);
-    for (int m = gw; m < MROWS; m += NGW) {
-        const float* xrow = (m < MCTX) ? xctx + (size_t)m * DM : xlat + (size_t)(m - MCTX) * DM;
-        const f32x4* xr = (const f32x4*)xrow + lane;
-        f32x4 v[4]; float s = 0.f;
-#pragma unroll
-        for (int j = 0; j < 4; ++j) { v[j] = xr[64 * j]; s += (v[j][0] * v[j][0] + v[j][1] * v[j][1]) + (v[j][2] * v[j][2] + v[j][3] * v[j][3]); }
-        const float rstd = 1.0f / sqrtf(wave_sum(s) * (1.f / DM) + EPS);
-        if (MODE == 0) {
-            const int mr = (m < MCTX) ? 8 : ((m - MCTX) >> 10);
-            const float* sh = mods + (size_t)mr * NMODC + (3 * ni) * DM; const float* sc = sh + DM;
-            unsigned long long* o8 = (unsigned long long*)(H + (size_t)m * DM) + lane;
-#pragma unroll
-            for (int j = 0; j < 4; ++j) { const int col = 4 * lane + 256 * j;
-                const f32x4 gv = *(const f32x4*)(g + col), sv = *(const f32x4*)(sc + col), hv = *(const f32x4*)(sh + col);
-                const f32x4 y = v[j] * rstd * gv * (sv + 1.0f) + hv;
-                o8[64 * j] = (unsigned long long)pk2(y[0], y[1]) | ((unsigned long long)pk2(y[2], y[3]) << 32); }
-        } else {
-            f32x4* yr = (f32x4*)(Y + (size_t)m * DM) + lane;
-#pragma unroll
-            for (int j = 0; j < 4; ++j) { const int col = 4 * lane + 256 * j; const f32x4 gv = *(const f32x4*)(g + col); yr[64 * j] = v[j] * rstd * gv; }
+    constexpr int NR = 6;
+    for (int row0 = gw * NR; row0 < MROWS; row0 += NGW * NR) {
+        f32x4 v[NR][4];
+#pragma unroll
+        for (int r = 0; r < NR; ++r) { const int m = row0 + r; const f32x4* xr = (const f32x4*)((m < MCTX) ? xctx + (size_t)m * DM : xlat + (size_t)(m - MCTX) * DM) + lane;
+#pragma unroll
+            for (int j = 0; j < 4; ++j) v[r][j] = xr[64 * j]; }
+        const int mr0 = (row0 < MCTX) ? 8 : ((row0 - MCTX) >> 10), mr5 = (row0 + NR - 1 < MCTX) ? 8 : ((row0 + NR - 1 - MCTX) >> 10);
+        f32x4 gv[4], sv[4], hv[4];
+#pragma unroll
+        for (int j = 0; j < 4; ++j) { const int col = 4 * lane + 256 * j; gv[j] = *(const f32x4*)(g + col);
+            if (MODE == 0) { const float* sh = mods + (size_t)mr0 * NMODC + (3 * ni) * DM + col; hv[j] = *(const f32x4*)sh; sv[j] = *(const f32x4*)(sh + DM); } }
+        float rstd[NR];
+#pragma unroll
+        for (int r = 0; r < NR; ++r) { float s = 0.f;
+#pragma unroll
+            for (int j = 0; j < 4; ++j) s += (v[r][j][0] * v[r][j][0] + v[r][j][1] * v[r][j][1]) + (v[r][j][2] * v[r][j][2] + v[r][j][3] * v[r][j][3]);
+            rstd[r] = s; }
+#pragma unroll
+        for (int o = 1; o < 64; o <<= 1) {
+#pragma unroll
+            for (int r = 0; r < NR; ++r) rstd[r] += __shfl_xor(rstd[r], o); }
+#pragma unroll
+        for (int r = 0; r < NR; ++r) rstd[r] = 1.0f / sqrtf(rstd[r] * (1.f / DM) + EPS);
+#pragma unroll
+        for (int r = 0; r < NR; ++r) { const int m = row0 + r;
+            if (MODE == 0) {
+                unsigned long long* o8 = (unsigned long long*)(H + (size_t)m * DM) + lane;
+                if (mr0 == mr5) {
+#pragma unroll
+                    for (int j = 0; j < 4; ++j) { const f32x4 y = v[r][j] * rstd[r] * gv[j] * (sv[j] + 1.0f) + hv[j];
+                        o8[64 * j] = (unsigned long long)pk2(y[0], y[1]) | ((unsigned long long)pk2(y[2], y[3]) << 32); }
+                } else {
+                    const int mr = (m < MCTX) ? 8 : ((m - MCTX) >> 10);
+#pragma unroll
+                    for (int j = 0; j < 4; ++j) { const float* sh = mods + (size_t)mr * NMODC + (3 * ni) * DM + 4 * lane + 256 * j;
+                        const f32x4 y = v[r][j] * rstd[r] * gv[j] * (*(const f32x4*)(sh + DM) + 1.0f) + *(const f32x4*)sh;
+                        o8[64 * j] = (unsigned long long)pk2(y[0], y[1]) | ((unsigned long long)pk2(y[2], y[3]) << 32); }
+                }
+            } else {
+                f32x4* yr = (f32x4*)(Y + (size_t)m * DM) + lane;
+#pragma unroll
+                for (int j = 0; j < 4; ++j) yr[64 * j] = v[r][j] * rstd[r] * gv[j];
+            }
         }
     }
 }
@@ -538,112 +562,132 @@
 
 #define MFMA16(a, b, c) __builtin_amdgcn_mfma_f32_16x16x32_bf16((a), (b), (c), 0, 0, 0)
 #define MFMA32(a, b, c) __builtin_amdgcn_mfma_f32_32x32x16_bf16((a), (b), (c), 0, 0, 0)
-#define LRU_GATE(pa, pi, xcv, kd, A_, B_) do { const float r_ = fast_sigmoid(pa), i_ = fast_sigmoid(pi); A_ = __builtin_amdgcn_exp2f(r_ * (kd)); \
-    B_ = __builtin_amdgcn_sqrtf(fmaxf(1.f - A_ * A_, 0.f)) * (i_ * (xcv)); } while (0)
-__device__ __forceinline__ void lru_unit(const Frame& F, const Args& A, int s, int n, int g, int lane) {
+#define LRU_GATE(pa, pi, xcv, kd, A_, B_) do { if (VAR & 4) { A_ = 0.9f + 1e-3f * (pa); B_ = (pi) * (xcv) + (kd); break; } const float r_ = fast_sigmoid(pa), i_ = fast_sigmoid(pi); A_ = __builtin_amdgcn_exp2f(r_ * (kd)); \
+    B_ = __builtin_amdgcn_sqrtf(1.f - A_ * A_) * (i_ * (xcv)); } while (0)
+typedef _Float16 f16x2_t __attribute__((ext_vector_type(2)));
+__device__ __forceinline__ unsigned pkh2(float lo, float hi) { f16x2_t v = {(_Float16)lo, (_Float16)hi}; return __builtin_bit_cast(unsigned, v); }
+__device__ __forceinline__ float h2lo(unsigned u) { return (float)__builtin_bit_cast(f16x2_t, u)[0]; }
+__device__ __forceinline__ float h2hi(unsigned u) { return (float)__builtin_bit_cast(f16x2_t, u)[1]; }
+constexpr int XCH_STRIDE = 80;
+constexpr int LRU_NTL = 8;
+template <int GS> __device__ __forceinline__ void lru_part(const Frame& F, const Args& A, int s, int n, int g, int wi, LAS float* xgrp, unsigned epoch, LAS unsigned char* stash, int lane, const int VAR) {
     const int d16 = lane & 15, q4 = lane >> 4;
-    const int T = (s < 16) ? TCTX : TLAT, CL = T >> 2, NTL = CL >> 2;
+    constexpr int CL = 32;
     const int rb = (s < 16) ? s * TCTX : MCTX + (s - 16) * TLAT;
     const int ch = 64 * n + 16 * g + d16;
     const int qa = d16 >> 2, sa = d16 & 3;
-    const bf16* xa = WSB(F, WS_H) + (size_t)(rb + qa * CL + sa) * DM + 64 * n + 8 * q4;
+    const bf16* xa = WSB(F, WS_H) + (size_t)(rb + (4 * wi + qa) * CL + sa) * DM + 64 * n + 8 * q4;
     const bf16* wb = WSB(F, WS_WL) + ((size_t)n * 64 + 16 * g + d16) * 64 + 8 * q4;
-    bf16x8 Bid[2];
-#pragma unroll
-    for (int ks = 0; ks < 2; ++ks)
+    const int trow = rb + (4 * wi + q4) * CL;
+    bf16* lo = WSB(F, WS_LO) + (size_t)trow * DM + ch;
+    const bf16* gg = WSB(F, WS_GG) + (size_t)trow * DM + ch;
+    bf16x8 X0[LRU_NTL], X1[LRU_NTL]; bf16 G4[LRU_NTL][4];
+#pragma unroll
+    for (int j = 0; j < LRU_NTL; ++j) { if (VAR & 8) { X0[j] = *(const bf16x8*)(xa + (size_t)(j & 1) * 8); X1[j] = *(const bf16x8*)(xa + (size_t)(j & 1) * 8 + 32); } else { X0[j] = *(const bf16x8*)(xa + (size_t)(4 * j) * DM); X1[j] = *(const bf16x8*)(xa + (size_t)(4 * j) * DM + 32); } }
+#pragma unroll
+    for (int j = 0; j < LRU_NTL; ++j)
+#pragma unroll
+        for (int r = 0; r < 4; ++r) G4[j][r] = (VAR & 2) ? (bf16)(0x3F80 + j + r) : gg[(size_t)(4 * j + r) * DM];
+    bf16x8 Bid[2], Baf[2], Bif[2], Bab[2], Bib[2];
+#pragma unroll
+    for (int ks = 0; ks < 2; ++ks) {
 #pragma unroll
         for (int j = 0; j < 8; ++j) Bid[ks][j] = (32 * ks + 8 * q4 + j == 16 * g + d16) ? (short)0x3F80 : (short)0;
+        Baf[ks] = *(const bf16x8*)(wb + (size_t)(0 * 16) * 4096 + 32 * ks); Bif[ks] = *(const bf16x8*)(wb + (size_t)(1 * 16) * 4096 + 32 * ks);
+        Bab[ks] = *(const bf16x8*)(wb + (size_t)(2 * 16) * 4096 + 32 * ks); Bib[ks] = *(const bf16x8*)(wb + (size_t)(3 * 16) * 4096 + 32 * ks); }
     const float baf = A.in[I_LRUBA][ch], bif = A.in[I_LRUBI][ch], bab = A.in[I_LRUBA][DLRU + ch], bib = A.in[I_LRUBI][DLRU + ch];
     const float kdf = -8.f * LOG2E * log1pf(expf(-A.in[I_LRULAM][ch])), kdb = -8.f * LOG2E * log1pf(expf(-A.in[I_LRULAM][DLRU + ch]));
     float h0f = 0.f, h0b = 0.f;
     if (s >= 16) { h0f = A.in[I_STATE][(size_t)((s - 16) * 2 + 0) * DLRU + ch]; h0b = A.in[I_STATE][(size_t)((s - 16) * 2 + 1) * DLRU + ch]; }
     const f32x4 z4 = {0.f, 0.f, 0.f, 0.f};
+    LAS v4u* stf = (LAS v4u*)(stash + lane * 16);
     float Hf, Hb;
     {
-        bf16x8 Baf[2], Bif[2], Bab[2], Bib[2];
-#pragma unroll
-        for (int ks = 0; ks < 2; ++ks) { Baf[ks] = *(const bf16x8*)(wb + (size_t)(0 * 16) * 4096 + 32 * ks); Bif[ks] = *(const bf16x8*)(wb + (size_t)(1 * 16) * 4096 + 32 * ks);
-            Bab[ks] = *(const bf16x8*)(wb + (size_t)(2 * 16) * 4096 + 32 * ks); Bib[ks] = *(const bf16x8*)(wb + (size_t)(3 * 16) * 4096 + 32 * ks); }
         float Pf = 1.f, Qf = 0.f, Pb = 1.f, Qb = 0.f;
-        for (int j = 0; j < NTL; ++j) {
-            const bf16x8 a0 = *(const bf16x8*)(xa + (size_t)(4 * j) * DM), a1 = *(const bf16x8*)(xa + (size_t)(4 * j) * DM + 32);
+#pragma unroll
+        for (int j = 0; j < LRU_NTL; ++j) {
+            const bf16x8 a0 = X0[j], a1 = X1[j];
             f32x4 caf = MFMA16(a0, Baf[0], z4), cif = MFMA16(a0, Bif[0], z4), cab = MFMA16(a0, Bab[0], z4), cib = MFMA16(a0, Bib[0], z4), cx = MFMA16(a0, Bid[0], z4);
             caf = MFMA16(a1, Baf[1], caf); cif = MFMA16(a1, Bif[1], cif); cab = MFMA16(a1, Bab[1], cab); cib = MFMA16(a1, Bib[1], cib); cx = MFMA16(a1, Bid[1], cx);
+            v4u wf, wbk;
 #pragma unroll
             for (int r = 0; r < 4; ++r) { float a, b;
-                LRU_GATE(caf[r] + baf, cif[r] + bif, cx[r], kdf, a, b); Qf = a * Qf + b; Pf *= a;
-                LRU_GATE(cab[r] + bab, cib[r] + bib, cx[r], kdb, a, b); Qb = Qb + Pb * b; Pb *= a; }
+                LRU_GATE(caf[r] + baf, cif[r] + bif, cx[r], kdf, a, b); Qf = a * Qf + b; Pf *= a; wf[r] = pkh2(1.f - a, b);
+                LRU_GATE(cab[r] + bab, cib[r] + bib, cx[r], kdb, a, b); Qb = Qb + Pb * b; Pb *= a; wbk[r] = pkh2(1.f - a, b); }
+            stf[j * 128] = wf; stf[j * 128 + 64] = wbk;
         }
-        { float h = h0f; Hf = h;
-#pragma unroll
-          for (int c = 0; c < 4; ++c) { const float p = __shfl(Pf, d16 + 16 * c), qq = __shfl(Qf, d16 + 16 * c); if (c == q4) Hf = h; h = p * h + qq; } }
-        { float h = h0b; Hb = h;
-#pragma unroll
-          for (int c = 3; c >= 0; --c) { const float p = __shfl(Pb, d16 + 16 * c), qq = __shfl(Qb, d16 + 16 * c); if (c == q4) Hb = h; h = p * h + qq; } }
-    }
-    bf16* lo = WSB(F, WS_LO) + (size_t)(rb + q4 * CL) * DM + ch;
-    const bf16* gg = WSB(F, WS_GG) + (size_t)(rb + q4 * CL) * DM + ch;
+        float pf[4], qf_[4], pb[4], qb[4];
+#pragma unroll
+        for (int c = 0; c < 4; ++c) { pf[c] = __shfl(Pf, d16 + 16 * c); qf_[c] = __shfl(Qf, d16 + 16 * c); pb[c] = __shfl(Pb, d16 + 16 * c); qb[c] = __shfl(Qb, d16 + 16 * c); }
+        float PFt = 1.f, QFt = 0.f, PBt = 1.f, QBt = 0.f;
+#pragma unroll
+        for (int c = 0; c < 4; ++c) { QFt = pf[c] * QFt + qf_[c]; PFt *= pf[c]; }
+#pragma unroll
+        for (int c = 3; c >= 0; --c) { QBt = pb[c] * QBt + qb[c]; PBt *= pb[c]; }
+        volatile LAS float* xb = xgrp + (epoch & 1u) * (GS * XCH_STRIDE);
+        volatile LAS float* xme = xb + wi * XCH_STRIDE;
+        if (q4 == 0) { xme[d16 * 4 + 0] = PFt; xme[d16 * 4 + 1] = QFt; xme[d16 * 4 + 2] = PBt; xme[d16 * 4 + 3] = QBt; }
+        asm volatile("s_waitcnt lgkmcnt(0)" ::: "memory");
+        if (lane == 0) ((volatile LAS unsigned*)xme)[64] = epoch;
+        asm volatile("s_waitcnt lgkmcnt(0)" ::: "memory");
+#pragma unroll
+        for (int w = 0; w < GS; ++w) { if (w != wi) { unsigned spins = 0; while (((volatile LAS unsigned*)(xb + w * XCH_STRIDE))[64] != epoch) { __builtin_amdgcn_s_sleep(1); if (++spins > (1u << 22)) break; } } }
+        asm volatile("" ::: "memory");
+        float cf = h0f, cb = h0b;
+#pragma unroll
+        for (int w = 0; w < GS; ++w) { if (w < wi) { const float p = xb[w * XCH_STRIDE + d16 * 4 + 0], q = xb[w * XCH_STRIDE + d16 * 4 + 1]; cf = p * cf + q; } }
+#pragma unroll
+        for (int w = GS - 1; w >= 0; --w) { if (w > wi) { const float p = xb[w * XCH_STRIDE + d16 * 4 + 2], q = xb[w * XCH_STRIDE + d16 * 4 + 3]; cb = p * cb + q; } }
+        { float h = cf; Hf = h;
+#pragma unroll
+          for (int c = 0; c < 4; ++c) { if (c == q4) Hf = h; h = pf[c] * h + qf_[c]; } }
+        { float h = cb; Hb = h;
+#pragma unroll
+          for (int c = 3; c >= 0; --c) { if (c == q4) Hb = h; h = pb[c] * h + qb[c]; } }
+    }
     {
-        bf16x8 Ba[2], Bi[2];
-#pragma unroll
-        for (int ks = 0; ks < 2; ++ks) { Ba[ks] = *(const bf16x8*)(wb + (size_t)(0 * 16) * 4096 + 32 * ks); Bi[ks] = *(const bf16x8*)(wb + (size_t)(1 * 16) * 4096 + 32 * ks); }
+        float h = Hb;
+#pragma unroll
+        for (int j = LRU_NTL - 1; j >= 0; --j) {
+            const v4u w = stf[j * 128 + 64]; f32x4 hv;
+#pragma unroll
+            for (int r = 3; r >= 0; --r) { h = h - h2lo(w[r]) * h + h2hi(w[r]); hv[r] = h; }
+            *(LAS f32x4*)&stf[j * 128 + 64] = hv;
+        }
+        if (VAR == 0 && s < 16 && wi == 0 && q4 == 0) F.out[OUT_ST + (size_t)(s * 2 + 1) * DLRU + ch] = h;
+    }
+    {
         float h = Hf;
-        for (int j = 0; j < NTL; ++j) {
-            const bf16x8 a0 = *(const bf16x8*)(xa + (size_t)(4 * j) * DM), a1 = *(const bf16x8*)(xa + (size_t)(4 * j) * DM + 32);
-            f32x4 ca = MFMA16(a0, Ba[0], z4), ci = MFMA16(a0, Bi[0], z4), cx = MFMA16(a0, Bid[0], z4);
-            ca = MFMA16(a1, Ba[1], ca); ci = MFMA16(a1, Bi[1], ci); cx = MFMA16(a1, Bid[1], cx);
-#pragma unroll
-            for (int r = 0; r < 4; ++r) { float a, b; LRU_GATE(ca[r] + baf, ci[r] + bif, cx[r], kdf, a, b); h = a * h + b; lo[(size_t)(4 * j + r) * DM] = f2bf(h); }
+#pragma unroll
+        for (int j = 0; j < LRU_NTL; ++j) {
+            const v4u w = stf[j * 128]; const f32x4 hb4 = *(const LAS f32x4*)&stf[j * 128 + 64];
+#pragma unroll
+            for (int r = 0; r < 4; ++r) { h = h - h2lo(w[r]) * h + h2hi(w[r]); const bf16 yv = f2bf((h + hb4[r]) * bf2f(G4[j][r])); if (VAR & 1) asm volatile("" :: "v"(yv)); else lo[(size_t)(4 * j + r) * DM] = yv; }
         }
-        if (s < 16 && q4 == 3) F.out[OUT_ST + (size_t)(s * 2 + 0) * DLRU + ch] = h;
-    }
-    {
-        bf16x8 Ba[2], Bi[2];
-#pragma unroll
-        for (int ks = 0; ks < 2; ++ks) { Ba[ks] = *(const bf16x8*)(wb + (size_t)(2 * 16) * 4096 + 32 * ks); Bi[ks] = *(const bf16x8*)(wb + (size_t)(3 * 16) * 4096 + 32 * ks); }
-        float h = Hb;
-        for (int j = NTL - 1; j >= 0; --j) {
-            const bf16x8 a0 = *(const bf16x8*)(xa + (size_t)(4 * j) * DM), a1 = *(const bf16x8*)(xa + (size_t)(4 * j) * DM + 32);
-            f32x4 ca = MFMA16(a0, Ba[0], z4), ci = MFMA16(a0, Bi[0], z4), cx = MFMA16(a0, Bid[0], z4);
-            ca = MFMA16(a1, Ba[1], ca); ci = MFMA16(a1, Bi[1], ci); cx = MFMA16(a1, Bid[1], cx);
-#pragma unroll
-            for (int r = 3; r >= 0; --r) { float a, b; LRU_GATE(ca[r] + bab, ci[r] + bib, cx[r], kdb, a, b); h = a * h + b;
-                const size_t o = (size_t)(4 * j + r) * DM; const float y = (bf2f(lo[o]) + h) * bf2f(gg[o]); lo[o] = f2bf(y); }
-        }
-        if (s < 16 && q4 == 0) F.out[OUT_ST + (size_t)(s * 2 + 1) * DLRU + ch] = h;
-    }
-}
-
-#define ATT_TILE(Kp, kpitch, VTp, vpitch, biasp) do { \
-    f32x16 s_; \
-    if (biasp) { _Pragma("unroll") for (int i_ = 0; i_ < 16; ++i_) s_[i_] = (biasp)[i_ * 64 + lane]; } \
-    else { _Pragma("unroll") for (int i_ = 0; i_ < 16; ++i_) s_[i_] = 0.f; } \
-    _Pragma("unroll") for (int ks_ = 0; ks_ < 4; ++ks_) { const bf16x8 kf_ = *(const bf16x8*)((Kp) + (size_t)r32 * (kpitch) + 16 * ks_ + 8 * hh); s_ = MFMA32(kf_, qf[ks_], s_); } \
-    float tm_ = fmaxf(fmaxf(s_[0], s_[1]), fmaxf(s_[2], s_[3])); \
-    _Pragma("unroll") for (int i_ = 4; i_ < 16; i_ += 4) tm_ = fmaxf(tm_, fmaxf(fmaxf(s_[i_], s_[i_ + 1]), fmaxf(s_[i_ + 2], s_[i_ + 3]))); \
-    tm_ = fmaxf(tm_, __shfl_xor(tm_, 32)); \
-    const float mn_ = fmaxf(mrun, tm_); const float al_ = __builtin_amdgcn_exp2f(mrun - mn_); mrun = mn_; \
-    float ps_ = 0.f; \
-    _Pragma("unroll") for (int i_ = 0; i_ < 16; ++i_) { s_[i_] = __builtin_amdgcn_exp2f(s_[i_] - mn_); ps_ += s_[i_]; } \
-    lrun = lrun * al_ + ps_; \
-    _Pragma("unroll") for (int i_ = 0; i_ < 16; ++i_) { o0[i_] *= al_; o1[i_] *= al_; } \
-    v4u pa_, pb_; \
-    pa_.x = pk2(s_[0], s_[1]); pa_.y = pk2(s_[2], s_[3]); pa_.z = pk2(s_[4], s_[5]); pa_.w = pk2(s_[6], s_[7]); \
-    pb_.x = pk2(s_[8], s_[9]); pb_.y = pk2(s_[10], s_[11]); pb_.z = pk2(s_[12], s_[13]); pb_.w = pk2(s_[14], s_[15]); \
-    const bf16x8 p0_ = __builtin_bit_cast(bf16x8, pa_), p1_ = __builtin_bit_cast(bf16x8, pb_); \
-    { const bf16* vp_ = (VTp) + (size_t)r32 * (vpitch) + 4 * hh; \
-      s16x4 l0_ = *(const s16x4*)vp_, h0_ = *(const s16x4*)(vp_ + 8), l1_ = *(const s16x4*)(vp_ + 16), h1_ = *(const s16x4*)(vp_ + 24); \
-      o0 = MFMA32(__builtin_shufflevector(l0_, h0_, 0, 1, 2, 3, 4, 5, 6, 7), p0_, o0); \
-      o0 = MFMA32(__builtin_shufflevector(l1_, h1_, 0, 1, 2, 3, 4, 5, 6, 7), p1_, o0); \
-      const bf16* vq_ = vp_ + (size_t)32 * (vpitch); \
-      s16x4 l2_ = *(const s16x4*)vq_, h2_ = *(const s16x4*)(vq_ + 8), l3_ = *(const s16x4*)(vq_ + 16), h3_ = *(const s16x4*)(vq_ + 24); \
-      o1 = MFMA32(__builtin_shufflevector(l2_, h2_, 0, 1, 2, 3, 4, 5, 6, 7), p0_, o1); \
-      o1 = MFMA32(__builtin_shufflevector(l3_, h3_, 0, 1, 2, 3, 4, 5, 6, 7), p1_, o1); } \
-} while (0)
-
-__device__ __forceinline__ void attn_unit(const Frame& F, int type, int b, int h, int qt, int lane) {
-    const int r32 = lane & 31, hh = lane >> 5;
-    const int qrow = (type == 0) ? b * TCTX + qt * 32 + r32 : MCTX + b * TLAT + qt * 32 + r32;
+        if (VAR == 0 && s < 16 && wi == GS - 1 && q4 == 3) F.out[OUT_ST + (size_t)(s * 2 + 0) * DLRU + ch] = h;
+    }
+}
+
+constexpr int ATT_PITCH = 144, ATT_TILE_B = 64 * ATT_PITCH, ATT_BUF_B = 2 * ATT_TILE_B;
+__device__ __forceinline__ float xhalf_max(float v) { auto rr = __builtin_amdgcn_permlane32_swap(__float_as_uint(v), __float_as_uint(v), false, false); return fmaxf(__uint_as_float(rr[0]), __uint_as_float(rr[1])); }
+__device__ __forceinline__ float xhalf_sum(float v) { auto rr = __builtin_amdgcn_permlane32_swap(__float_as_uint(v), __float_as_uint(v), false, false); return __uint_as_float(rr[0]) + __uint_as_float(rr[1]); }
+struct AttSrc { const bf16* kp; const bf16* vp; int kpitch, vpitch; };
+__device__ __forceinline__ AttSrc att_src(const Frame& F, int type, int b, int h, int krmin, int i) {
+    AttSrc r;
+    if (type == 0) { r.kp = WSB(F, WS_K) + (size_t)(b * TCTX + i * 64) * DATT + h * 64; r.kpitch = DATT; r.vp = WSB(F, WS_VT) + (size_t)(b * 8 + h) * 64 * TCTX + i * 64; r.vpitch = TCTX; }
+    else if (i < 4) { r.kp = WSB(F, WS_CK) + ((size_t)(b * 8 + h) * 256 + i * 64) * 64; r.kpitch = 64; r.vp = WSB(F, WS_CVT) + (size_t)(b * 8 + h) * 64 * 256 + i * 64; r.vpitch = 256; }
+    else { const int tok = (krmin + i - 4) * 64; r.kp = WSB(F, WS_K) + (size_t)(MCTX + b * TLAT + tok) * DATT + h * 64; r.kpitch = DATT;
+           r.vp = WSB(F, WS_VT) + VT_LAT_OFF + (size_t)(b * 8 + h) * 64 * TLAT + tok; r.vpitch = TLAT; }
+    return r;
+}
+__device__ __forceinline__ void attn_wg_unit(const Frame& F, int type, int b, int h, int r0) {
+    const int tid = F.tid, lane = F.lane, wave = F.wave, r32 = lane & 31, hh = lane >> 5;
+    LAS unsigned char* ring = F.lds + RING_OFF;
+    const int krmin = (type == 0) ? 0 : min(max(r0 - 4, 0), 8), krmax = (type == 0) ? 0 : min(max(r0 - 1, 0), 8) + 7;
+    const int NS = (type == 0) ? 4 : 4 + (krmax - krmin + 1);
+    const int qr = r0 + (wave >> 1), qh = wave & 1, rs = min(max(qr - 4, 0), 8);
+    const int qrow = (type == 0) ? b * TCTX + wave * 32 + r32 : MCTX + b * TLAT + qr * 64 + qh * 32 + r32;
+    const float* BT = WSF(F, WS_BT);
     bf16x8 qf[4];
 #pragma unroll
     for (int ks = 0; ks < 4; ++ks) qf[ks] = *(const bf16x8*)(WSB(F, WS_Q) + (size_t)qrow * DATT + h * 64 + 16 * ks + 8 * hh);
@@ -651,25 +695,68 @@
 #pragma unroll
     for (int i = 0; i < 16; ++i) { o0[i] = 0.f; o1[i] = 0.f; }
     float mrun = -1e30f, lrun = 0.f;
-    const float* nobias = nullptr;
-    if (type == 0) {
-        const bf16* Kb = WSB(F, WS_K) + (size_t)(b * TCTX) * DATT + h * 64;
-        const bf16* Vb = WSB(F, WS_VT) + (size_t)(b * 8 + h) * 64 * TCTX;
-        for (int kt = 0; kt < 8; ++kt) ATT_TILE(Kb + (size_t)(kt * 32) * DATT, DATT, Vb + kt * 32, TCTX, nobias);
-    } else {
-        const bf16* Kc = WSB(F, WS_CK) + (size_t)(b * 8 + h) * 256 * 64;
-        const bf16* Vc = WSB(F, WS_CVT) + (size_t)(b * 8 + h) * 64 * 256;
-        for (int kt = 0; kt < 8; ++kt) ATT_TILE(Kc + (size_t)(kt * 32) * 64, 64, Vc + kt * 32, 256, nobias);
-        const int r = qt >> 1, qh = qt & 1, rs = min(max(r - 4, 0), 8);
-        const bf16* Kb = WSB(F, WS_K) + (size_t)(MCTX + b * TLAT) * DATT + h * 64;
-        const bf16* Vb = WSB(F, WS_VT) + VT_LAT_OFF + (size_t)(b * 8 + h) * 64 * TLAT;
-        const float* BT = WSF(F, WS_BT);
-        for (int kk = 0; kk < 16; ++kk) { const int kr = rs + (kk >> 1), kc = kk & 1, tok = kr * 64 + kc * 32;
-            const float* bp = BT + ((size_t)(((h * 15 + (kr - r + 7)) * 2 + qh) * 2 + kc)) * 1024;
-            ATT_TILE(Kb + (size_t)tok * DATT, DATT, Vb + tok, TLAT, bp); }
-    }
-    const float lt = lrun + __shfl_xor(lrun, 32);
-    const float inv = 1.f / lt;
+    const int srow = tid >> 3, schunk = tid & 7;
+    const int sdst = srow * ATT_PITCH + schunk * 16;
+#define ATT_BIASP(i_, act_, p0_, p1_) do { const int kr_ = krmin + (i_) - 4; act_ = (type == 0) || (i_) < 4 || (kr_ >= rs && kr_ < rs + 8); \
+        const bool win_ = (type == 1) && (i_) >= 4 && act_; const size_t t0_ = win_ ? (size_t)(((h * 15 + (kr_ - qr + 7)) * 2 + qh) * 2) : (size_t)480; \
+        p0_ = BT + t0_ * 1024 + lane; p1_ = win_ ? p0_ + 1024 : p0_; } while (0)
+    {
+        const AttSrc s0 = att_src(F, type, b, h, krmin, 0);
+        const v4u kv = *(const v4u*)(s0.kp + (size_t)srow * s0.kpitch + schunk * 8), vv = *(const v4u*)(s0.vp + (size_t)srow * s0.vpitch + schunk * 8);
+        *(LAS v4u*)(ring + sdst) = kv; *(LAS v4u*)(ring + ATT_TILE_B + sdst) = vv;
+    }
+    f32x16 bc0, bc1; bool act;
+    { const float *p0, *p1; ATT_BIASP(0, act, p0, p1);
+#pragma unroll
+      for (int i = 0; i < 16; ++i) { bc0[i] = p0[i * 64]; bc1[i] = p1[i * 64]; } }
+    __syncthreads();
+    for (int i = 0; i < NS; ++i) {
+        const int inx = (i + 1 < NS) ? i + 1 : i;
+        const AttSrc sn = att_src(F, type, b, h, krmin, inx);
+        const v4u kvn = *(const v4u*)(sn.kp + (size_t)srow * sn.kpitch + schunk * 8), vvn = *(const v4u*)(sn.vp + (size_t)srow * sn.vpitch + schunk * 8);
+        f32x16 bn0, bn1; bool actn;
+        { const float *p0, *p1; ATT_BIASP(inx, actn, p0, p1);
+#pragma unroll
+          for (int k = 0; k < 16; ++k) { bn0[k] = p0[k * 64]; bn1[k] = p1[k * 64]; } }
+        asm volatile("" ::: "memory"); __builtin_amdgcn_sched_barrier(0);
+        if (act) {
+            const LAS unsigned char* kb = ring + (i & 1) * ATT_BUF_B + r32 * ATT_PITCH + 16 * hh;
+            const LAS unsigned char* vb = ring + (i & 1) * ATT_BUF_B + ATT_TILE_B + r32 * ATT_PITCH + 8 * hh;
+            f32x16 s0 = bc0, s1 = bc1;
+#pragma unroll
+            for (int ks = 0; ks < 4; ++ks) { const bf16x8 k0 = *(const LAS bf16x8*)(kb + 32 * ks), k1 = *(const LAS bf16x8*)(kb + 32 * ATT_PITCH + 32 * ks);
+                s0 = MFMA32(k0, qf[ks], s0); s1 = MFMA32(k1, qf[ks], s1); }
+            float tm = fmaxf(fmaxf(s0[0], s0[1]), fmaxf(s1[0], s1[1]));
+#pragma unroll
+            for (int k = 2; k < 16; k += 2) tm = fmaxf(tm, fmaxf(fmaxf(s0[k], s0[k + 1]), fmaxf(s1[k], s1[k + 1])));
+            tm = xhalf_max(tm);
+            const float mn = fmaxf(mrun, tm), al = __builtin_amdgcn_exp2f(mrun - mn); mrun = mn;
+            float ps = 0.f;
+#pragma unroll
+            for (int k = 0; k < 16; ++k) { s0[k] = __builtin_amdgcn_exp2f(s0[k] - mn); s1[k] = __builtin_amdgcn_exp2f(s1[k] - mn); ps += s0[k] + s1[k]; }
+            lrun = lrun * al + ps;
+#pragma unroll
+            for (int k = 0; k < 16; ++k) { o0[k] *= al; o1[k] *= al; }
+            v4u pa, pb, pc, pd;
+            pa.x = pk2(s0[0], s0[1]); pa.y = pk2(s0[2], s0[3]); pa.z = pk2(s0[4], s0[5]); pa.w = pk2(s0[6], s0[7]);
+            pb.x = pk2(s0[8], s0[9]); pb.y = pk2(s0[10], s0[11]); pb.z = pk2(s0[12], s0[13]); pb.w = pk2(s0[14], s0[15]);
+            pc.x = pk2(s1[0], s1[1]); pc.y = pk2(s1[2], s1[3]); pc.z = pk2(s1[4], s1[5]); pc.w = pk2(s1[6], s1[7]);
+            pd.x = pk2(s1[8], s1[9]); pd.y = pk2(s1[10], s1[11]); pd.z = pk2(s1[12], s1[13]); pd.w = pk2(s1[14], s1[15]);
+            const bf16x8 pf[4] = {__builtin_bit_cast(bf16x8, pa), __builtin_bit_cast(bf16x8, pb), __builtin_bit_cast(bf16x8, pc), __builtin_bit_cast(bf16x8, pd)};
+#pragma unroll
+            for (int st = 0; st < 4; ++st) {
+                const s16x4 a0 = *(const LAS s16x4*)(vb + 32 * st), a1 = *(const LAS s16x4*)(vb + 32 * st + 16);
+                const s16x4 c0 = *(const LAS s16x4*)(vb + 32 * ATT_PITCH + 32 * st), c1 = *(const LAS s16x4*)(vb + 32 * ATT_PITCH + 32 * st + 16);
+                o0 = MFMA32(__builtin_shufflevector(a0, a1, 0, 1, 2, 3, 4, 5, 6, 7), pf[st], o0);
+                o1 = MFMA32(__builtin_shufflevector(c0, c1, 0, 1, 2, 3, 4, 5, 6, 7), pf[st], o1);
+            }
+        }
+        { LAS unsigned char* nb = ring + ((i + 1) & 1) * ATT_BUF_B; *(LAS v4u*)(nb + sdst) = kvn; *(LAS v4u*)(nb + ATT_TILE_B + sdst) = vvn; }
+        bc0 = bn0; bc1 = bn1; act = actn;
+        __syncthreads();
+    }
+#undef ATT_BIASP
+    const float inv = 1.f / xhalf_sum(lrun);
     bf16* op = WSB(F, WS_AO) + (size_t)qrow * DATT + h * 64 + 4 * hh;
 #pragma unroll
     for (int g4 = 0; g4 < 4; ++g4) {
@@ -680,19 +767,29 @@
     }
 }
 
-__device__ __forceinline__ void mixing_phase(const Frame& F, const Args& A) {
+__device__ __forceinline__ void mixing_phase(const Frame& F, const Args& A, int mask, const int VAR) {
     const int lane = F.lane, wave = F.wave;
-    constexpr int N_LRU_LONG = 8 * 64, N_LRU_SHORT = 16 * 64, N_NA = 8 * 8 * 32, N_CA = 16 * 8 * 8;
-    if (wave < 2) {
-        for (int u = blockIdx.x * 2 + wave; u < N_LRU_LONG; u += F.G * 2) { const int s = 16 + (u >> 6), ng = u & 63; lru_unit(F, A, s, ng >> 2, ng & 3, lane); }
-    } else {
-        const int slot = blockIdx.x * 6 + (wave - 2), nslot = F.G * 6;
-        for (int u = slot; u < N_LRU_SHORT + N_NA + N_CA; u += nslot) {
-            int r = u;
-            if (r < N_LRU_SHORT) { const int s = r >> 6, ng = r & 63; lru_unit(F, A, s, ng >> 2, ng & 3, lane); continue; } r -= N_LRU_SHORT;
-            if (r < N_NA) { attn_unit(F, 1, r >> 8, (r >> 5) & 7, r & 31, lane); continue; } r -= N_NA;
-            attn_unit(F, 0, r >> 6, (r >> 3) & 7, r & 7, lane);
-        }
+    LAS float* xl_ = (LAS float*)(F.lds + LDSCTL_OFF + 1024);
+    LAS float* xs_ = xl_ + 2 * 8 * XCH_STRIDE;
+    for (int u = F.tid; u < 2 * (2 * 8 * XCH_STRIDE); u += NWAVES * 64) ((volatile LAS unsigned*)xl_)[u] = 0u;
+    asm volatile("s_waitcnt lgkmcnt(0)" ::: "memory"); __syncthreads();
+    if ((F.G & 7) != 0) return;
+    const int G8 = F.G >> 3, xg = blockIdx.x & 7, ix = blockIdx.x >> 3;
+    if (mask & 1) {
+    for (int v = ix; v < 32; v += G8) { const int bh = xg * 8 + (v >> 2); attn_wg_unit(F, 1, bh >> 3, bh & 7, 4 * (v & 3)); }
+    for (int v = ix; v < 32; v += G8) { const int e = v & 3; if (e == 0 || e == 3) { const int bh = xg * 16 + (v >> 2) * 2 + (e == 3 ? 1 : 0); attn_wg_unit(F, 0, bh >> 3, bh & 7, 0); } }
+    }
+    if (!(mask & 2)) return;
+    __syncthreads();
+    LAS unsigned char* stash = F.lds + RING_OFF + wave * 16384;
+#ifndef PROBE_LRULOOP
+#define PROBE_LRULOOP 1
+#endif
+    unsigned epl = 1, eps = 1;
+    for (int it = 0; it < PROBE_LRULOOP; ++it) {
+    { for (int v = ix; v < 64; v += G8) { const int sn = xg * 16 + (v >> 2), g = v & 3; lru_part<8>(F, A, 16 + (sn >> 4), sn & 15, g, wave, xl_, epl, stash, lane, VAR); ++epl; } }
+    { const int pi = wave >> 1, wi = wave & 1;
+      for (int v = ix * 4 + pi; v < 128; v += G8 * 4) { const int sn = xg * 32 + (v >> 2), g = v & 3; lru_part<2>(F, A, sn >> 4, sn & 15, g, wi, xs_ + pi * (2 * 2 * XCH_STRIDE), eps, stash, lane, VAR); ++eps; } }
     }
 }
 
@@ -714,44 +811,62 @@
     float* const xres = F.out + OUT_Y;
     float* const xres_lat = xres + (size_t)MCTX * DM;
 
-    if (IN(0)) { p0_prep(F, args); SEAM(0); }
-    if (IN(1)) { norm_phase<0>(F, args.in[I_XP], args.in[I_XS], args.in[I_NORMG], 0, WSB(F, WS_H), nullptr); SEAM(1); }
-    if (IN(2)) {
+#ifndef PROBE_PH
+#define PROBE_PH (-1)
+#endif
+#ifndef PROBE_REPS
+#define PROBE_REPS 1
+#endif
+#define RUNPH(k, ...) do { if (IN(k)) { { const int rep_ = 0; (void)rep_; __VA_ARGS__ } \
+    if ((k) == PROBE_PH && PROBE_REPS >= 2) { xcd_barrier(bar); { const int rep_ = 1; (void)rep_; __VA_ARGS__ } } \
+    if ((k) == PROBE_PH && PROBE_REPS >= 3) { xcd_barrier(bar); { const int rep_ = 2; (void)rep_; __VA_ARGS__ } } SEAM(k); } } while (0)
+    RUNPH(0, p0_prep(F, args, rep_ == 0););
+#ifdef PROBE_BARS
+    if (IN(0) && IN(1)) { for (int i_ = 0; i_ < PROBE_BARS; ++i_) xcd_barrier(bar); }
+#endif
+    RUNPH(1, norm_phase<0>(F, args.in[I_XP], args.in[I_XS], args.in[I_NORMG], 0, WSB(F, WS_H), nullptr););
+    RUNPH(2,
         pg8::Gemm g{WSB(F, WS_H), WSB(F, WS_W1IN), MROWS, NFF, DM}; pg8::StaticOrder S; S.init(MROWS, NFF, F.G, (int)blockIdx.x);
         EpiSwiglu E{WSB(F, WS_ACT)};
-        pg8::gemm_phase<EpiSwiglu, pg8::StaticOrder, true, true>(F.lds + RING_OFF, g, S, E); SEAM(2); }
-    if (IN(3)) {
+        pg8::gemm_phase<EpiSwiglu, pg8::StaticOrder, true, true>(F.lds + RING_OFF, g, S, E););
+    RUNPH(3,
         pg8::Gemm g{WSB(F, WS_ACT), WSB(F, WS_W1OUT), MROWS, DM, DFF}; pg8::StaticOrder S; S.init(MROWS, DM, F.G, (int)blockIdx.x);
         EpiResid E{args.in[I_XP], args.in[I_XS], xres, WSF(F, WS_MODS) + 2 * DM, 0.5f};
-        pg8::gemm_phase<EpiResid, pg8::StaticOrder, true, true>(F.lds + RING_OFF, g, S, E); SEAM(3); }
-    if (IN(4)) { norm_phase<0>(F, xres, xres_lat, args.in[I_NORMG] + DM, 1, WSB(F, WS_H), nullptr); SEAM(4); }
-    if (IN(5)) {
+        pg8::gemm_phase<EpiResid, pg8::StaticOrder, true, true>(F.lds + RING_OFF, g, S, E););
+    RUNPH(4, norm_phase<0>(F, xres, xres_lat, args.in[I_NORMG] + DM, 1, WSB(F, WS_H), nullptr););
+    RUNPH(5,
         pg8::Gemm g{WSB(F, WS_H), WSB(F, WS_WIN), MROWS, INW, DM}; pg8::StaticOrder S; S.init(MROWS, INW, F.G, (int)blockIdx.x);
         EpiInProj E{WSB(F, WS_Q), WSB(F, WS_VT), WSB(F, WS_XL), F.out + OUT_CK};
-        pg8::gemm_phase<EpiInProj, pg8::StaticOrder, true, true>(F.lds + RING_OFF, g, S, E); SEAM(5); }
-    if (IN(6)) { conv_phase(F, args.in[I_CONVW], args.in[I_CONVB]); SEAM(6); }
-    if (IN(7)) { mixing_phase(F, args); SEAM(7); }
-    if (IN(8)) {
+        pg8::gemm_phase<EpiInProj, pg8::StaticOrder, true, true>(F.lds + RING_OFF, g, S, E););
+    RUNPH(6, conv_phase(F, args.in[I_CONVW], args.in[I_CONVB]););
+#ifndef PROBE_SUB
+#define PROBE_SUB 3
+#endif
+#ifndef PROBE_VAR
+#define PROBE_VAR 0
+#endif
+    RUNPH(7, mixing_phase(F, args, rep_ == 0 ? 3 : PROBE_SUB, rep_ == 0 ? 0 : PROBE_VAR););
+    RUNPH(8,
         pg8::StaticOrder S; S.init(MROWS, DM, F.G, (int)blockIdx.x);
         { pg8::Gemm g{WSB(F, WS_AO), WSB(F, WS_WBA), MROWS, DM, DATT}; EpiMerge<false> E{WSB(F, WS_SGA), WSB(F, WS_H)};
           pg8::gemm_phase<EpiMerge<false>, pg8::StaticOrder, true, true>(F.lds + RING_OFF, g, S, E); }
         { pg8::Gemm g{WSB(F, WS_LO), WSB(F, WS_WBL), MROWS, DM, DLRU}; EpiMerge<true> E{WSB(F, WS_SGB), WSB(F, WS_H)};
-          pg8::gemm_phase<EpiMerge<true>, pg8::StaticOrder, true, true>(F.lds + RING_OFF, g, S, E); }
-        SEAM(8); }
-    if (IN(9)) {
+          pg8::gemm_phase<EpiMerge<true>, pg8::StaticOrder, true, true>(F.lds + RING_OFF, g, S, E); });
+    RUNPH(9,
         pg8::Gemm g{WSB(F, WS_H), WSB(F, WS_WOUT), MROWS, DM, DM}; pg8::StaticOrder S; S.init(MROWS, DM, F.G, (int)blockIdx.x);
         EpiResid E{xres, xres_lat, xres, WSF(F, WS_MODS) + 5 * DM, 1.0f};
-        pg8::gemm_phase<EpiResid, pg8::StaticOrder, true, true>(F.lds + RING_OFF, g, S, E); SEAM(9); }
-    if (IN(10)) { norm_phase<0>(F, xres, xres_lat, args.in[I_NORMG] + 2 * DM, 2, WSB(F, WS_H), nullptr); SEAM(10); }
-    if (IN(11)) {
+        pg8::gemm_phase<EpiResid, pg8::StaticOrder, true, true>(F.lds + RING_OFF, g, S, E););
+    RUNPH(10, norm_phase<0>(F, xres, xres_lat, args.in[I_NORMG] + 2 * DM, 2, WSB(F, WS_H), nullptr););
+    RUNPH(11,
         pg8::Gemm g{WSB(F, WS_H), WSB(F, WS_W2IN), MROWS, NFF, DM}; pg8::StaticOrder S; S.init(MROWS, NFF, F.G, (int)blockIdx.x);
         EpiSwiglu E{WSB(F, WS_ACT)};
-        pg8::gemm_phase<EpiSwiglu, pg8::StaticOrder, true, true>(F.lds + RING_OFF, g, S, E); SEAM(11); }
-    if (IN(12)) {
+        pg8::gemm_phase<EpiSwiglu, pg8::StaticOrder, true, true>(F.lds + RING_OFF, g, S, E););
+    RUNPH(12,
         pg8::Gemm g{WSB(F, WS_ACT), WSB(F, WS_W2OUT), MROWS, DM, DFF}; pg8::StaticOrder S; S.init(MROWS, DM, F.G, (int)blockIdx.x);
         EpiResid E{xres, xres_lat, xres, WSF(F, WS_MODS) + 8 * DM, 0.5f};
-        pg8::gemm_phase<EpiResid, pg8::StaticOrder, true, true>(F.lds + RING_OFF, g, S, E); SEAM(12); }
-    if (IN(13)) { norm_phase<1>(F, xres, xres_lat, args.in[I_FINALG], 0, nullptr, xres); }
+        pg8::gemm_phase<EpiResid, pg8::StaticOrder, true, true>(F.lds + RING_OFF, g, S, E););
+    RUNPH(13, norm_phase<1>(F, xres, xres_lat, args.in[I_FINALG], 0, nullptr, xres););
+#undef RUNPH
 #undef IN
 #undef SEAM
 }
```

Result: faster. 1.082 ms (-10.4%).
